# Optimization experiments

Hardware: AMD Instinct MI355X
Metric: run time of the kernel (lower is better)

The kernel has to match this reference:

```python
"""One inference step (prompt group + sample group) of a 2-layer interleaved hybrid decoder.

Layer i uses token mixer (i mod 2): 0 = gated DeltaNet (single combined input projection,
short causal conv on q/k/v, l2-normalised q/k, per-head data-dependent decay, delta-rule
recurrence evaluated in chunked WY form, gated RMSNorm, output projection); 1 = multi-scale
causal pooling mixer (four channel groups, trailing windows 2/4/8/16, mean minus token, per-group
linear map, per-channel scale). Every layer is followed by a gated ConvFFN (causal depthwise
conv of width 3 between up-projection and activation). Pre-RMSNorm, plain residual adds,
final RMSNorm. 16 learned meta tokens are prepended to prompt sequences and dropped from y_prompt.

Inputs:
  x_prompt (BATCH, SEQ, D_MODEL), x_sample (DEC_BATCH, DEC_SEQ, D_MODEL)
  state_gdn_conv (N_A, DEC_BATCH, GDN_CONV_W-1, GDN_CONV_CH)  last pre-conv q/k/v rows
  state_gdn_rec  (N_A, DEC_BATCH, GDN_HEADS, GDN_DK, GDN_DV)  delta-rule matrix state
  state_pool     (N_B, DEC_BATCH, POOL_BUF, D_MODEL)          last normed pooling-input rows
  state_ffn_conv (DEPTH, DEC_BATCH, FFN_CONV_W-1, 2*D_FF)     last up-projected ConvFFN rows
  weights (see setup_inputs)
Returns (y_prompt (BATCH, SEQ, D_MODEL), y_sample (DEC_BATCH, DEC_SEQ, D_MODEL),
  p_gdn_conv (N_A, BATCH, GDN_CONV_W-1, GDN_CONV_CH), p_gdn_rec (N_A, BATCH, GDN_HEADS, GDN_DK, GDN_DV),
  p_pool (N_B, BATCH, POOL_BUF, D_MODEL), p_ffn_conv (DEPTH, BATCH, FFN_CONV_W-1, 2*D_FF),
  s_gdn_conv, s_gdn_rec, s_pool, s_ffn_conv  (same layouts with leading DEC_BATCH))
"""
import math
import jax, jax.numpy as jnp
from jax import lax

D_MODEL = 1024
BATCH = 8
SEQ = 2048
DEPTH = 2
DEC_BATCH = 128
DEC_SEQ = 8
PAST_LEN = 16384

N_MIXERS = 2
N_A = (DEPTH + N_MIXERS - 1) // N_MIXERS
N_B = DEPTH // N_MIXERS
N_META = 16
EPS = 1e-6
GDN_HEADS = 8
GDN_DK = 128
GDN_DV = 128
GDN_KEY = GDN_HEADS * GDN_DK
GDN_VAL = GDN_HEADS * GDN_DV
GDN_CONV_CH = 2 * GDN_KEY + GDN_VAL
GDN_PROJ = GDN_CONV_CH + GDN_VAL + 2 * GDN_HEADS
GDN_CONV_W = 4
GDN_CHUNK = 64
POOL_WINDOWS = (2, 4, 8, 16)
POOL_GROUPS = 4
POOL_GW = D_MODEL // POOL_GROUPS
POOL_BUF = max(POOL_WINDOWS) - 1
D_FF = 2816
FFN_CONV_W = 3


def rmsnorm(x, w):
    xf = x.astype(jnp.float32)
    y = xf * lax.rsqrt(jnp.mean(xf * xf, axis=-1, keepdims=True) + EPS)
    return (y * w.astype(jnp.float32)).astype(x.dtype)


def l2norm(x):
    return x * lax.rsqrt(jnp.sum(x * x, axis=-1, keepdims=True) + EPS)


def causal_dwconv(prev, x, w):
    width = w.shape[0]
    L = x.shape[1]
    xcat = jnp.concatenate([prev.astype(x.dtype), x], axis=1)
    out = w[0].astype(x.dtype) * xcat[:, :L]
    for j in range(1, width):
        out = out + w[j].astype(x.dtype) * xcat[:, j:j + L]
    return out, xcat[:, L:]


def _to_blocks(t, pad, chunk):
    t = jnp.pad(t, [(0, 0), (pad, 0)] + [(0, 0)] * (t.ndim - 2))
    t = t.reshape((t.shape[0], t.shape[1] // chunk, chunk) + t.shape[2:])
    return jnp.moveaxis(t, 3, 1)


def gated_delta_rule(q, k, v, g, beta, S0, chunk):
    B, L, H, _ = q.shape
    DV = v.shape[-1]
    pad = (-L) % chunk
    q, k, v, g, beta = [_to_blocks(t.astype(jnp.float32), pad, chunk) for t in (q, k, v, g, beta)]
    G = jnp.cumsum(g, axis=-1)
    idx = jnp.arange(chunk)
    causal = idx[:, None] >= idx[None, :]
    strict = idx[:, None] > idx[None, :]
    decay = jnp.exp(jnp.where(causal, G[..., :, None] - G[..., None, :], -jnp.inf))
    kk = jnp.einsum('bhnid,bhnjd->bhnij', k, k)
    lower = jnp.where(strict, beta[..., :, None] * kk * decay, 0.0)
    eye = jnp.eye(chunk, dtype=jnp.float32)
    T = lax.linalg.triangular_solve(lower + eye, jnp.broadcast_to(eye, lower.shape),
                                    left_side=True, lower=True, unit_diagonal=True)
    U = jnp.einsum('bhnij,bhnje->bhnie', T, v * beta[..., None])
    W = jnp.einsum('bhnij,bhnjd->bhnid', T, k * (beta * jnp.exp(G))[..., None])
    A = jnp.einsum('bhnid,bhnjd->bhnij', q, k) * decay
    q_dec = q * jnp.exp(G)[..., None]
    k_dec = k * jnp.exp(G[..., -1:] - G)[..., None]
    g_tot = jnp.exp(G[..., -1])
    blocks = tuple(jnp.moveaxis(t, 2, 0) for t in (U, W, A, q_dec, k_dec, g_tot))

    def step(S, blk):
        U_c, W_c, A_c, qd_c, kd_c, gt_c = blk
        v_new = U_c - jnp.einsum('bhid,bhde->bhie', W_c, S)
        o = jnp.einsum('bhid,bhde->bhie', qd_c, S) + jnp.einsum('bhij,bhje->bhie', A_c, v_new)
        S = S * gt_c[..., None, None] + jnp.einsum('bhid,bhie->bhde', kd_c, v_new)
        return S, o

    S, o = lax.scan(step, S0.astype(jnp.float32), blocks)
    o = jnp.transpose(o, (1, 0, 3, 2, 4)).reshape(B, -1, H, DV)[:, pad:]
    return o, S


def gdn_mixer(h, conv_prev, S0, w_in, conv_w, A_log, dt_bias, norm_w, w_out, chunk):
    B, L, _ = h.shape
    proj = jnp.einsum('bld,de->ble', h, w_in)
    qkv = proj[..., :GDN_CONV_CH]
    z = proj[..., GDN_CONV_CH:GDN_CONV_CH + GDN_VAL]
    b_logit = proj[..., GDN_CONV_CH + GDN_VAL:GDN_CONV_CH + GDN_VAL + GDN_HEADS]
    a_logit = proj[..., GDN_CONV_CH + GDN_VAL + GDN_HEADS:]
    qkv_c, conv_new = causal_dwconv(conv_prev, qkv, conv_w)
    qkv_c = jax.nn.silu(qkv_c.astype(jnp.float32))
    q = qkv_c[..., :GDN_KEY].reshape(B, L, GDN_HEADS, GDN_DK)
    k = qkv_c[..., GDN_KEY:2 * GDN_KEY].reshape(B, L, GDN_HEADS, GDN_DK)
    v = qkv_c[..., 2 * GDN_KEY:].reshape(B, L, GDN_HEADS, GDN_DV)
    q = l2norm(q) * (GDN_DK ** -0.5)
    k = l2norm(k)
    beta = jax.nn.sigmoid(b_logit.astype(jnp.float32))
    g = -jnp.exp(A_log.astype(jnp.float32)) * jax.nn.softplus(
        a_logit.astype(jnp.float32) + dt_bias.astype(jnp.float32))
    o, S = gated_delta_rule(q, k, v, g, beta, S0, chunk)
    o = o * lax.rsqrt(jnp.mean(o * o, axis=-1, keepdims=True) + EPS) * norm_w.astype(jnp.float32)
    o = o * jax.nn.silu(z.astype(jnp.float32)).reshape(B, L, GDN_HEADS, GDN_DV)
    out = jnp.einsum('ble,ed->bld', o.reshape(B, L, GDN_VAL).astype(h.dtype), w_out)
    return out, conv_new, S


def pool_mixer(h, prev, start_pos, w_grp, scale):
    B, L, _ = h.shape
    hcat = jnp.concatenate([prev.astype(h.dtype), h], axis=1)
    csum = jnp.cumsum(hcat.astype(jnp.float32), axis=1)
    csum = jnp.concatenate([jnp.zeros((B, 1, D_MODEL), jnp.float32), csum], axis=1)
    off = POOL_BUF + 1
    pos = start_pos + jnp.arange(L)
    hf = h.astype(jnp.float32)
    outs = []
    for gi, win in enumerate(POOL_WINDOWS):
        lo, hi = gi * POOL_GW, (gi + 1) * POOL_GW
        wsum = csum[:, off:off + L, lo:hi] - csum[:, off - win:off - win + L, lo:hi]
        cnt = jnp.minimum(win, pos + 1).astype(jnp.float32)[None, :, None]
        pooled = wsum / cnt - hf[..., lo:hi]
        outs.append(jnp.einsum('blc,ce->ble', pooled, w_grp[gi].astype(jnp.float32)))
    out = jnp.concatenate(outs, axis=-1) * scale.astype(jnp.float32)
    return out.astype(h.dtype), hcat[:, L:]


def conv_ffn(h, prev, w_up, conv_w, conv_b, w_down):
    u = jnp.einsum('bld,df->blf', h, w_up)
    uc, buf = causal_dwconv(prev, u, conv_w)
    uc = uc + conv_b.astype(uc.dtype)
    a, b = uc[..., :D_FF], uc[..., D_FF:]
    return jnp.einsum('blf,fd->bld', jax.nn.silu(a) * b, w_down), buf


def trunk(x, gdn_conv_prev, gdn_S0, pool_prev, ffn_prev, start_pos, chunk,
          norm_mix, norm_ffn, gdn_w_in, gdn_conv_w, gdn_A_log, gdn_dt_bias, gdn_norm_w, gdn_w_out,
          pool_w, pool_scale, ffn_w_up, ffn_conv_w, ffn_conv_b, ffn_w_down, norm_final):
    conv_new, S_new, pool_new, ffn_new = [], [], [], []
    for i in range(DEPTH):
        j = i // N_MIXERS
        h = rmsnorm(x, norm_mix[i])
        if i % N_MIXERS == 0:
            m, c, S = gdn_mixer(h, gdn_conv_prev[j], gdn_S0[j], gdn_w_in[j], gdn_conv_w[j],
                                gdn_A_log[j], gdn_dt_bias[j], gdn_norm_w[j], gdn_w_out[j], chunk)
            conv_new.append(c)
            S_new.append(S)
        else:
            m, pbuf = pool_mixer(h, pool_prev[j], start_pos, pool_w[j], pool_scale[j])
            pool_new.append(pbuf)
        x = x + m.astype(x.dtype)
        h = rmsnorm(x, norm_ffn[i])
        f, fbuf = conv_ffn(h, ffn_prev[i], ffn_w_up[i], ffn_conv_w[i], ffn_conv_b[i], ffn_w_down[i])
        ffn_new.append(fbuf)
        x = x + f.astype(x.dtype)
    y = rmsnorm(x, norm_final)
    return y, jnp.stack(conv_new), jnp.stack(S_new), jnp.stack(pool_new), jnp.stack(ffn_new)


def setup_inputs(seed: int = 0) -> dict:
    key = jax.random.key(seed)
    ks = jax.random.split(key, 22)

    def nrm(k, shape, s):
        return jax.random.normal(k, shape, jnp.float32) * s

    dt = jnp.exp(jax.random.uniform(ks[12], (N_A, GDN_HEADS), jnp.float32,
                                    minval=math.log(1e-3), maxval=math.log(1e-1)))
    return {
        'x_prompt': nrm(ks[0], (BATCH, SEQ, D_MODEL), 1.0),
        'x_sample': nrm(ks[1], (DEC_BATCH, DEC_SEQ, D_MODEL), 1.0),
        'state_gdn_conv': nrm(ks[2], (N_A, DEC_BATCH, GDN_CONV_W - 1, GDN_CONV_CH), 1.0),
        'state_gdn_rec': nrm(ks[3], (N_A, DEC_BATCH, GDN_HEADS, GDN_DK, GDN_DV), GDN_DK ** -0.5),
        'state_pool': nrm(ks[4], (N_B, DEC_BATCH, POOL_BUF, D_MODEL), 1.0),
        'state_ffn_conv': nrm(ks[5], (DEPTH, DEC_BATCH, FFN_CONV_W - 1, 2 * D_FF), 1.0),
        'meta_tokens': nrm(ks[6], (N_META, D_MODEL), 1.0),
        'norm_mix': 1.0 + nrm(ks[7], (DEPTH, D_MODEL), 0.02),
        'norm_ffn': 1.0 + nrm(ks[8], (DEPTH, D_MODEL), 0.02),
        'gdn_w_in': nrm(ks[9], (N_A, D_MODEL, GDN_PROJ), D_MODEL ** -0.5),
        'gdn_conv_w': nrm(ks[10], (N_A, GDN_CONV_W, GDN_CONV_CH), GDN_CONV_W ** -0.5),
        'gdn_A_log': jnp.log(jax.random.uniform(ks[11], (N_A, GDN_HEADS), jnp.float32, minval=1.0, maxval=16.0)),
        'gdn_dt_bias': dt + jnp.log(-jnp.expm1(-dt)),
        'gdn_norm_w': 1.0 + nrm(ks[13], (N_A, GDN_DV), 0.02),
        'gdn_w_out': nrm(ks[14], (N_A, GDN_VAL, D_MODEL), GDN_VAL ** -0.5),
        'pool_w': nrm(ks[15], (N_B, POOL_GROUPS, POOL_GW, POOL_GW), POOL_GW ** -0.5),
        'pool_scale': 1.0 + nrm(ks[16], (N_B, D_MODEL), 0.05),
        'ffn_w_up': nrm(ks[17], (DEPTH, D_MODEL, 2 * D_FF), D_MODEL ** -0.5),
        'ffn_conv_w': nrm(ks[18], (DEPTH, FFN_CONV_W, 2 * D_FF), FFN_CONV_W ** -0.5),
        'ffn_conv_b': nrm(ks[19], (DEPTH, 2 * D_FF), 0.01),
        'ffn_w_down': nrm(ks[20], (DEPTH, D_FF, D_MODEL), D_FF ** -0.5),
        'norm_final': 1.0 + nrm(ks[21], (D_MODEL,), 0.02),
    }


def reference(x_prompt, x_sample, state_gdn_conv, state_gdn_rec, state_pool, state_ffn_conv,
              meta_tokens, norm_mix, norm_ffn, gdn_w_in, gdn_conv_w, gdn_A_log, gdn_dt_bias,
              gdn_norm_w, gdn_w_out, pool_w, pool_scale, ffn_w_up, ffn_conv_w, ffn_conv_b,
              ffn_w_down, norm_final):
    Bp = x_prompt.shape[0]
    dtp = x_prompt.dtype
    meta = jnp.broadcast_to(meta_tokens.astype(dtp)[None], (Bp, N_META, D_MODEL))
    xp = jnp.concatenate([meta, x_prompt], axis=1)
    zc = jnp.zeros((N_A, Bp, GDN_CONV_W - 1, GDN_CONV_CH), dtp)
    zS = jnp.zeros((N_A, Bp, GDN_HEADS, GDN_DK, GDN_DV), jnp.float32)
    zp = jnp.zeros((N_B, Bp, POOL_BUF, D_MODEL), dtp)
    zf = jnp.zeros((DEPTH, Bp, FFN_CONV_W - 1, 2 * D_FF), dtp)
    yp, p_conv, p_rec, p_pool, p_ffn = trunk(
        xp, zc, zS, zp, zf, 0, GDN_CHUNK,
        norm_mix, norm_ffn, gdn_w_in, gdn_conv_w, gdn_A_log, gdn_dt_bias, gdn_norm_w, gdn_w_out,
        pool_w, pool_scale, ffn_w_up, ffn_conv_w, ffn_conv_b, ffn_w_down, norm_final)
    y_sample, s_conv, s_rec, s_pool, s_ffn = trunk(
        x_sample, state_gdn_conv, state_gdn_rec, state_pool, state_ffn_conv, PAST_LEN,
        min(GDN_CHUNK, x_sample.shape[1]),
        norm_mix, norm_ffn, gdn_w_in, gdn_conv_w, gdn_A_log, gdn_dt_bias, gdn_norm_w, gdn_w_out,
        pool_w, pool_scale, ffn_w_up, ffn_conv_w, ffn_conv_b, ffn_w_down, norm_final)
    y_prompt = yp[:, N_META:]
    return (y_prompt, y_sample, p_conv, p_rec, p_pool, p_ffn, s_conv, s_rec, s_pool, s_ffn)
```

## Files before the change

kernel.hip:

```cpp
#include <hip/hip_runtime.h>
#include <hip/hip_cooperative_groups.h>
#include <cstdio>
#include <cstdint>
namespace cg = cooperative_groups;

#define LAS __attribute__((address_space(3)))
typedef unsigned short bf16_t;
typedef short bf16x8 __attribute__((ext_vector_type(8)));
typedef float f32x4 __attribute__((ext_vector_type(4)));
typedef float f32x2 __attribute__((ext_vector_type(2)));
typedef unsigned u32x4 __attribute__((ext_vector_type(4)));
typedef unsigned u32x2 __attribute__((ext_vector_type(2)));

constexpr int D = 1024, BATCH = 8, SEQ = 2048, NMETA = 16, LP = SEQ + NMETA  , NPROMPT = BATCH * LP  ;
constexpr int DECB = 128, DECS = 8, NSAMP = DECB * DECS  , T = NPROMPT + NSAMP  , TP = 17664  ;
constexpr int NH = 8, DK = 128, DV = 128, CONVCH = 3072, GPROJ = 4112, DFF = 2816, DFF2 = 5632;
constexpr float EPS = 1e-6f;
constexpr int NWAVES = 8, NTHREADS = 512;
#ifndef REP_G1
#define REP_G1 1
#endif
#ifndef REP_P3
#define REP_P3 1
#endif
#ifndef REP_UP
#define REP_UP 1
#endif
#ifndef REP_RN
#define REP_RN 1
#endif

constexpr size_t O_YP = 0, O_YS = O_YP + (size_t)BATCH * SEQ * D, O_PCONV = O_YS + (size_t)NSAMP * D, O_PREC = O_PCONV + (size_t)BATCH * 3 * CONVCH,
                 O_PPOOL = O_PREC + (size_t)BATCH * NH * DK * DV, O_PFFN = O_PPOOL + (size_t)BATCH * 15 * D, O_SCONV = O_PFFN + (size_t)2 * BATCH * 2 * DFF2,
                 O_SREC = O_SCONV + (size_t)DECB * 3 * CONVCH, O_SPOOL = O_SREC + (size_t)DECB * NH * DK * DV, O_SFFN = O_SPOOL + (size_t)DECB * 15 * D,
                 O_END = O_SFFN + (size_t)2 * DECB * 2 * DFF2;

constexpr size_t MiB = 1u << 20;
constexpr size_t WS_CTL = 0, WS_GT = 128 * 1024, WS_RSS = 256 * 1024  , WS_WOUT = 1 * MiB, WS_BG = 3 * MiB, WS_QKV = 5 * MiB, WS_Z = 109 * MiB, WS_R1 = 144 * MiB, WS_HB0 = 144 * MiB, WS_WIN = 179 * MiB;
constexpr size_t WS_X = 5 * MiB, WS_XB = 74 * MiB  , WS_ACT = 109 * MiB, WS_WUP = 220 * MiB, WS_WDN = 242 * MiB, WS_WP = 253 * MiB, WS_END = 256 * MiB;
constexpr int N_REC_WS = (int)((WS_END - WS_R1) / 73728);
static_assert(WS_QKV + (size_t)TP * CONVCH * 2 <= WS_Z && WS_Z + (size_t)TP * D * 2 <= WS_R1 && WS_HB0 + (size_t)TP * D * 2 <= WS_WIN && WS_WIN + (size_t)4352 * D * 2 <= WS_END, "ws map 1");
static_assert(WS_RSS + (size_t)3 * TP * 4 <= WS_WOUT && WS_X + (size_t)TP * D * 4 <= WS_XB && WS_XB + (size_t)TP * D * 2 <= WS_ACT && WS_ACT + (size_t)TP * DFF * 2 <= WS_WUP && WS_WUP + (size_t)2 * DFF2 * D * 2 <= WS_WDN && WS_WDN + (size_t)2 * D * DFF * 2 <= WS_WP && WS_WP + (size_t)D * 256 * 2 <= WS_END, "ws map 2");
static_assert((size_t)(2112 - N_REC_WS) * 73728 <= (size_t)BATCH * SEQ * D * 4, "GDN records spill into y_prompt");
constexpr int LDS_BYTES = 163840;
constexpr int LDS_MISC = 163776;
constexpr int LDS_BND = 131072;

__device__ __forceinline__ float bf2f(bf16_t b) { return __uint_as_float(((unsigned)b) << 16); }
typedef __bf16 bf16x2_t __attribute__((ext_vector_type(2)));
__device__ __forceinline__ unsigned cvt_pk_bf16(float lo, float hi) { const bf16x2_t r = __builtin_convertvector((f32x2){lo, hi}, bf16x2_t); return __builtin_bit_cast(unsigned, r); }
__device__ __forceinline__ float silu_f(float x) { return x * __builtin_amdgcn_rcpf(1.0f + __expf(-x)); }
__device__ __forceinline__ float wave_sum(float v) {
#pragma unroll
    for (int o = 1; o < 64; o <<= 1) v += __shfl_xor(v, o);
    return v;
}
__device__ __forceinline__ const float* x0_row(const float* xp, const float* xs, const float* meta, int r) {
    if (r < NPROMPT) { const int b = r / LP, t = r - b * LP; return t < NMETA ? meta + (size_t)t * D : xp + ((size_t)b * SEQ + (t - NMETA)) * D; }
    if (r < T) return xs + (size_t)(r - NPROMPT) * D;
    return nullptr;
}
__device__ __forceinline__ int fresh_tid() { int t = threadIdx.x; asm volatile("" : "+v"(t)); return t; }
template <int CTRL> __device__ __forceinline__ float dpp_r(float src) {
    return __builtin_bit_cast(float, __builtin_amdgcn_update_dpp(__builtin_bit_cast(int, src), __builtin_bit_cast(int, src), CTRL, 0xf, 0xf, false));
}
template <int CTRL> __device__ __forceinline__ float dpp_f(float old, float src) {
    return __builtin_bit_cast(float, __builtin_amdgcn_update_dpp(__builtin_bit_cast(int, old), __builtin_bit_cast(int, src), CTRL, 0xf, 0xf, false));
}

namespace pg8 {
constexpr int BM = 256, BK = 64, HALF = 128, HTB = HALF * BK * 2, STAGE_BYTES = 8 * HTB, NXCD = 8, WGM = 8;
__host__ __device__ __forceinline__ int lds_byte(int r, int c) { const int st = (r >> 4) * 2 + (c >> 5), rr = r & 15, cc = c & 31, ob = rr * 64 + cc * 2; return st * 1024 + (ob ^ (((ob >> 9) & 1) << 5)); }
__host__ __device__ __forceinline__ void stage_rc(int b, int& R, int& C) { const int st = b / 1024, sb = b % 1024, swz = sb ^ (((sb >> 9) & 1) << 5); R = (st >> 1) * 16 + swz / 64; C = (st & 1) * 32 + (swz % 64) / 2; }
__host__ __device__ __forceinline__ int perm32(int rho) { const int n = rho >> 4, i = rho & 15; return 8 * (i >> 2) + 4 * n + (i & 3); }

struct Unit { int pm, pn, q; };
struct Gemm { const bf16_t* A; const bf16_t* Bt; int lda, K; int a_colstep; };

__device__ __forceinline__ int tile_row0(int pm, bool ffn) { return ffn ? (pm < 65 ? 254 * pm : NPROMPT + 256 * (pm - 65)) : 256 * pm; }

struct StaticOrder {
    int nM, nN, nwg, G, c; bool ffn, samp;
    __device__ void init(int nM_, int nN_, int G_, int c_, bool ffn_, bool samp_ = false) { nM = ffn_ ? 65 : nM_; nN = nN_; nwg = nM * nN; G = G_; c = c_; ffn = ffn_; samp = samp_; }
    __device__ bool next(int i, Unit& u) const {
        u.q = 0;
        if (samp) { int sidx = c - nwg % G; if (sidx < 0) sidx += G; if (i > 0 || sidx >= 4 * nN) return false; u.pm = 65 + (sidx & 3); u.pn = sidx >> 2; return true; }
        const long L = (long)i * G + c; if (L >= nwg) return false;
        int wgid = (int)L; { const int q = nwg / NXCD, r = nwg % NXCD, xcd = wgid % NXCD, off = wgid / NXCD; wgid = (xcd < r ? xcd * (q + 1) : r * (q + 1) + (xcd - r) * q) + off; }
        const int nig = WGM * nN, gid = wgid / nig, fm = gid * WGM, gsz = (nM - fm) < WGM ? (nM - fm) : WGM;
        u.pm = fm + ((wgid % nig) % gsz); u.pn = (wgid % nig) / gsz; return true;
    }
};

struct TailOrder : StaticOrder {
    __device__ __forceinline__ bool next(int i, Unit& u) const {
        const int rows1 = (G / nN) < nM ? (G / nN) : nM, n1 = rows1 * nN;
        int pm = 0, pn = 0, q = 0; bool ok = true;
        if (i == 0 && c < n1) {
            int wgid = c; { const int qq = n1 / NXCD, r = n1 % NXCD, xcd = wgid % NXCD, off = wgid / NXCD; wgid = (xcd < r ? xcd * (qq + 1) : r * (qq + 1) + (xcd - r) * qq) + off; }
            const int nig = WGM * nN, gid = wgid / nig, fm = gid * WGM, gsz = (rows1 - fm) < WGM ? (rows1 - fm) : WGM;
            pm = fm + ((wgid % nig) % gsz); pn = (wgid % nig) / gsz;
        } else {
            const int idx = i == 0 ? (c - n1) : (G - n1) + (i - 1) * G + c;
            ok = idx < 2 * (nM - rows1) * nN;
            const int t = idx >> 1; pm = rows1 + t / nN; pn = t % nN; q = 1 + (idx & 1);
        }
        u.pm = pm; u.pn = pn; u.q = q; return ok;
    }
};

template <class Epi, bool ALIGN_EPI, bool SP2, class Ord = StaticOrder>
__device__ __forceinline__ void gemm_phase(LAS unsigned char* lds, const Gemm g, const Ord& S, const Epi& E) {
    const int tid = fresh_tid(), wid = __builtin_amdgcn_readfirstlane(tid >> 6), lane = tid & 63, wr = wid >> 2, wc = wid & 3, fr = lane & 15, fq = lane >> 4;
    int K_ = g.K, lda_ = g.lda, acs_ = g.a_colstep; asm volatile("" : "+s"(K_), "+s"(lda_), "+s"(acs_));
    const int K = K_, nt = K / BK, lda = lda_, acs = acs_;
    unsigned voffA[2], voffB[2];
#pragma unroll
    for (int i = 0; i < 2; ++i) { int R, C; stage_rc(tid * 16 + i * 8192, R, C); const int Rb = Epi::PERM ? ((R & ~31) + perm32(R & 31)) : R;
        voffA[i] = (unsigned)(R * lda + C) * 2u; voffB[i] = (unsigned)(Rb * K + C) * 2u; }
    const size_t kstep = (size_t)(BK * 2);
    const size_t hstepA = (size_t)HALF * lda * 2, hstepB = (size_t)HALF * K * 2;
    const size_t tstepB = 2 * hstepB;
    const unsigned ldsw = (unsigned)wid * 1024u;
    const int aoff = lds_byte(wr * 64 + fr, fq * 8), boff = lds_byte(wc * 32 + fr, fq * 8);
#define PG8_SA(b, h) (((b) * 2 + (h)) * HTB)
#define PG8_SB(b, h) ((4 + (b) * 2 + (h)) * HTB)
#define PG8_STAGE(bufoff, gbase, voff) do { _Pragma("unroll") for (int _i = 0; _i < 2; ++_i) \
        __builtin_amdgcn_global_load_lds((const unsigned*)((const char*)(gbase) + (voff)[_i]), (LAS unsigned*)(lds + (bufoff) + ldsw + _i * 8192), 16, 0, 0); } while (0)
#define PG8_LDA(dst, b, h) do { _Pragma("unroll") for (int m = 0; m < 4; ++m) _Pragma("unroll") for (int k = 0; k < 2; ++k) dst[m][k] = *(const LAS bf16x8*)(lds + PG8_SA(b, h) + aoff + m * 2048 + k * 1024); } while (0)
#define PG8_LDB(dst, b, h) do { _Pragma("unroll") for (int n = 0; n < 2; ++n) _Pragma("unroll") for (int k = 0; k < 2; ++k) dst[n][k] = *(const LAS bf16x8*)(lds + PG8_SB(b, h) + boff + n * 2048 + k * 1024); } while (0)
#define PG8_MMA(ai, bj, At, Bt) do { __builtin_amdgcn_s_setprio(1); _Pragma("unroll") for (int m = 0; m < 4; ++m) _Pragma("unroll") for (int n = 0; n < 2; ++n) _Pragma("unroll") for (int k = 0; k < 2; ++k) \
        acc[ai][bj][m][n] = __builtin_amdgcn_mfma_f32_16x16x32_bf16(Bt[n][k], At[m][k], acc[ai][bj][m][n], 0, 0, 0); __builtin_amdgcn_s_setprio(0); } while (0)
#define PG8_WAIT_V(n) asm volatile("s_waitcnt vmcnt(" #n ")" ::: "memory")
#define PG8_WAIT_L(n) asm volatile("s_waitcnt lgkmcnt(" #n ")" ::: "memory")
#define PG8_BAR __builtin_amdgcn_s_barrier()
#define PG8_SCHED __builtin_amdgcn_sched_barrier(0)
    Unit cur, nxt; int ui = 0;
    if (!S.next(0, cur)) return;
    f32x4 acc[2][2][4][2];
#pragma unroll
    for (int a = 0; a < 2; ++a)
#pragma unroll
        for (int b = 0; b < 2; ++b)
#pragma unroll
            for (int m = 0; m < 4; ++m)
#pragma unroll
                for (int n = 0; n < 2; ++n) acc[a][b][m][n] = (f32x4){0.f, 0.f, 0.f, 0.f};
    bf16x8 At[4][2], B0[2][2], B1[2][2];
#define PG8_ROW0(u) (tile_row0((u).pm, S.ffn) + ((u).q == 2 ? HALF : 0))
    const char* cA = (const char*)g.A + ((size_t)PG8_ROW0(cur) * lda + (size_t)cur.pn * acs) * 2; const char* cB = (const char*)g.Bt + (size_t)cur.pn * tstepB;
    if constexpr (SP2) {
        PG8_STAGE(PG8_SB(0, 0), cB, voffB); PG8_STAGE(PG8_SB(0, 1), cB + hstepB, voffB); PG8_STAGE(PG8_SA(0, 0), cA, voffA); PG8_STAGE(PG8_SA(0, 1), cA + hstepA, voffA);
        if (wr == 1) PG8_BAR;
        PG8_WAIT_V(2); PG8_BAR;
        PG8_STAGE(PG8_SB(1, 0), cB + kstep, voffB); PG8_STAGE(PG8_SA(1, 0), cA + kstep, voffA); PG8_STAGE(PG8_SB(1, 1), cB + hstepB + kstep, voffB);
        PG8_WAIT_V(6); PG8_BAR;
    } else {
        PG8_STAGE(PG8_SB(0, 0), cB, voffB); PG8_STAGE(PG8_SA(0, 0), cA, voffA); PG8_STAGE(PG8_SB(0, 1), cB + hstepB, voffB); PG8_STAGE(PG8_SA(0, 1), cA + hstepA, voffA);
        if (wr == 1) PG8_BAR;
        PG8_WAIT_V(4); PG8_BAR;
        PG8_STAGE(PG8_SB(1, 0), cB + kstep, voffB); PG8_STAGE(PG8_SA(1, 0), cA + kstep, voffA); PG8_STAGE(PG8_SB(1, 1), cB + hstepB + kstep, voffB);
        PG8_WAIT_V(6); PG8_BAR;
    }
    for (;;) {
        const bool has_next = S.next(ui + 1, nxt);
        const char* nA = has_next ? (const char*)g.A + ((size_t)PG8_ROW0(nxt) * lda + (size_t)nxt.pn * acs) * 2 : cA; const char* nB = has_next ? (const char*)g.Bt + (size_t)nxt.pn * tstepB : cB;
#pragma unroll 1
        for (int t = 0; t < nt; t += 2) {
            const bool last = (t == nt - 2);
            const char* a1 = cA + (size_t)(t + 1) * kstep;
            const char* a2 = last ? nA : cA + (size_t)(t + 2) * kstep; const char* b2 = last ? nB : cB + (size_t)(t + 2) * kstep;
            const char* a3 = a2 + kstep; const char* b3 = b2 + kstep;
            int full = __builtin_amdgcn_readfirstlane(cur.q == 0 ? 1 : 0); asm volatile("" : "+s"(full));
            if constexpr (SP2) {
            PG8_LDB(B0, 0, 0); PG8_LDB(B1, 0, 1); PG8_SCHED; PG8_LDA(At, 0, 0); PG8_STAGE(PG8_SA(1, 1), a1 + hstepA, voffA);
            PG8_WAIT_V(8); PG8_WAIT_L(0); PG8_BAR; PG8_MMA(0, 0, At, B0); PG8_MMA(0, 1, At, B1); PG8_BAR; PG8_SCHED;
            PG8_LDA(At, 0, 1); PG8_STAGE(PG8_SB(0, 0), b2, voffB); PG8_STAGE(PG8_SB(0, 1), b2 + hstepB, voffB); PG8_STAGE(PG8_SA(0, 0), a2, voffA);
            PG8_WAIT_V(8); PG8_WAIT_L(0); PG8_BAR; if (full) { PG8_MMA(1, 0, At, B0); PG8_MMA(1, 1, At, B1); } PG8_BAR; PG8_SCHED;
            PG8_LDB(B0, 1, 0); PG8_LDB(B1, 1, 1); PG8_SCHED; PG8_LDA(At, 1, 0); PG8_STAGE(PG8_SA(0, 1), a2 + hstepA, voffA);
            PG8_WAIT_V(8); PG8_WAIT_L(0); PG8_BAR; PG8_MMA(0, 0, At, B0); PG8_MMA(0, 1, At, B1); PG8_BAR; PG8_SCHED;
            PG8_LDA(At, 1, 1); PG8_STAGE(PG8_SB(1, 0), b3, voffB); PG8_STAGE(PG8_SB(1, 1), b3 + hstepB, voffB); PG8_STAGE(PG8_SA(1, 0), a3, voffA);
            PG8_WAIT_V(8); PG8_WAIT_L(0); PG8_BAR; if (full) { PG8_MMA(1, 0, At, B0); PG8_MMA(1, 1, At, B1); } PG8_BAR; PG8_SCHED;
            } else {
            PG8_LDB(B0, 0, 0); PG8_SCHED; PG8_LDA(At, 0, 0); PG8_STAGE(PG8_SA(1, 1), a1 + hstepA, voffA);
            PG8_WAIT_L(8); PG8_BAR; PG8_WAIT_L(0); PG8_MMA(0, 0, At, B0); PG8_BAR; PG8_SCHED;
            PG8_LDB(B1, 0, 1); PG8_STAGE(PG8_SB(0, 0), b2, voffB);
            PG8_BAR; PG8_WAIT_L(0); PG8_MMA(0, 1, At, B1); PG8_BAR;
            PG8_LDA(At, 0, 1); PG8_STAGE(PG8_SA(0, 0), a2, voffA);
            PG8_BAR; PG8_WAIT_L(0); PG8_MMA(1, 0, At, B0); PG8_BAR; PG8_SCHED;
            PG8_STAGE(PG8_SB(0, 1), b2 + hstepB, voffB);
            PG8_WAIT_V(6); PG8_BAR; PG8_MMA(1, 1, At, B1); PG8_BAR;
            PG8_LDB(B0, 1, 0); PG8_SCHED; PG8_LDA(At, 1, 0); PG8_STAGE(PG8_SA(0, 1), a2 + hstepA, voffA);
            PG8_WAIT_L(8); PG8_BAR; PG8_WAIT_L(0); PG8_MMA(0, 0, At, B0); PG8_BAR; PG8_SCHED;
            PG8_LDB(B1, 1, 1); PG8_STAGE(PG8_SB(1, 0), b3, voffB);
            PG8_BAR; PG8_WAIT_L(0); PG8_MMA(0, 1, At, B1); PG8_BAR;
            PG8_LDA(At, 1, 1); PG8_STAGE(PG8_SA(1, 0), a3, voffA);
            PG8_BAR; PG8_WAIT_L(0); PG8_MMA(1, 0, At, B0); PG8_BAR; PG8_SCHED;
            PG8_STAGE(PG8_SB(1, 1), b3 + hstepB, voffB);
            PG8_WAIT_V(6); PG8_BAR; PG8_MMA(1, 1, At, B1); PG8_BAR;
            }
        }
        if constexpr (ALIGN_EPI) { if (wr == 0) PG8_BAR; }
        E(acc, cur, PG8_ROW0(cur), wr, wc, fr, fq);
        if (!has_next) break;
#pragma unroll
        for (int a = 0; a < 2; ++a)
#pragma unroll
            for (int b = 0; b < 2; ++b)
#pragma unroll
                for (int m = 0; m < 4; ++m)
#pragma unroll
                    for (int n = 0; n < 2; ++n) acc[a][b][m][n] = (f32x4){0.f, 0.f, 0.f, 0.f};
        cur = nxt; cA = nA; cB = nB; ++ui;
        if constexpr (ALIGN_EPI) { if (wr == 1) PG8_BAR; }
    }
    PG8_WAIT_V(0);
    if constexpr (!ALIGN_EPI) { if (wr == 0) PG8_BAR; }
    PG8_BAR;
#undef PG8_ROW0
#undef PG8_SA
#undef PG8_SB
#undef PG8_STAGE
#undef PG8_LDA
#undef PG8_LDB
#undef PG8_MMA
#undef PG8_WAIT_V
#undef PG8_WAIT_L
#undef PG8_BAR
#undef PG8_SCHED
}

struct EpiQKVZ {
    static constexpr bool PERM = true;
    bf16_t* qkv; bf16_t* zb; float* bg; const float* A_log; const float* dt_bias;
    __device__ __forceinline__ void operator()(f32x4 (&acc)[2][2][4][2], const Unit& u, int row0t, int wr, int wc, int fr, int fq) const {
        if (u.pn == 16) {
            if (wc == 0 && fq < 2) {
                float nA[4], db[4];
#pragma unroll
                for (int e = 0; e < 4; ++e) { nA[e] = 0.f; db[e] = 0.f; }
#pragma unroll
                for (int ai = 0; ai < 2; ++ai)
#pragma unroll
                    for (int m = 0; m < 4; ++m) { const int r = row0t + wr * 64 + fr + ai * HALF + m * 16;
#pragma unroll
                        for (int n = 0; n < 2; ++n) { const f32x4 v = acc[ai][0][m][n]; f32x4 o;
                            if (fq == 0) {
#pragma unroll
                                for (int e = 0; e < 4; ++e) o[e] = 1.0f / (1.0f + __expf(-v[e])); }
                            else {
#pragma unroll
                                for (int e = 0; e < 4; ++e) { const int h = 4 * n + e; const float xx = v[e] + dt_bias[h]; const float sp = xx > 20.f ? xx : log1pf(__expf(xx)); o[e] = -__expf(A_log[h]) * sp; } }
                            *(f32x4*)(bg + (size_t)r * 16 + 8 * fq + 4 * n) = o; } }
            }
            return;
        }
        const int row0 = row0t + wr * 64 + fr; bf16_t* base; int ldc, colt;
        if (u.pn < 12) { base = qkv; ldc = CONVCH; colt = u.pn * BM; } else { base = zb; ldc = D; colt = (u.pn - 12) * BM; }
        const int col0 = colt + wc * 32 + 8 * fq;
#pragma unroll
        for (int ai = 0; ai < 2; ++ai)
#pragma unroll
            for (int m = 0; m < 4; ++m) { bf16_t* rowp = base + (size_t)(row0 + ai * HALF + m * 16) * ldc + col0;
#pragma unroll
                for (int bj = 0; bj < 2; ++bj) { const f32x4 v0 = acc[ai][bj][m][0], v1 = acc[ai][bj][m][1];
                    u32x4 w; w.x = cvt_pk_bf16(v0[0], v0[1]); w.y = cvt_pk_bf16(v0[2], v0[3]); w.z = cvt_pk_bf16(v1[0], v1[1]); w.w = cvt_pk_bf16(v1[2], v1[3]);
                    *(u32x4*)(rowp + bj * HALF) = w; } }
    }
};
template <bool FIRST> struct EpiRes {
    static constexpr bool PERM = true;
    const float* xp; const float* xs; const float* meta; bf16_t* xb; float* rss;
    __device__ __forceinline__ void operator()(f32x4 (&acc)[2][2][4][2], const Unit& u, int row0t, int wr, int wc, int fr, int fq) const {
        const int row0 = row0t + wr * 64 + fr, col0 = u.pn * BM + wc * 32 + 8 * fq;
#pragma unroll
        for (int ai = 0; ai < 2; ++ai) { if (ai == 1 && u.q != 0) break;
#pragma unroll
            for (int m = 0; m < 4; ++m) { const int r = row0 + ai * HALF + m * 16; bf16_t* rowp = xb + (size_t)r * D + col0;
                const float* src = FIRST ? x0_row(xp, xs, meta, r) : nullptr; float ss = 0.f;
#pragma unroll
                for (int bj = 0; bj < 2; ++bj) { f32x4 b0 = (f32x4){0.f, 0.f, 0.f, 0.f}, b1 = b0;
                    if (FIRST) { if (src) { b0 = *(const f32x4*)(src + col0 + bj * HALF); b1 = *(const f32x4*)(src + col0 + bj * HALF + 4); } }
                    else { const u32x4 w = *(const u32x4*)(rowp + bj * HALF);
                        b0 = (f32x4){__uint_as_float(w.x << 16), __uint_as_float(w.x & 0xffff0000u), __uint_as_float(w.y << 16), __uint_as_float(w.y & 0xffff0000u)};
                        b1 = (f32x4){__uint_as_float(w.z << 16), __uint_as_float(w.z & 0xffff0000u), __uint_as_float(w.w << 16), __uint_as_float(w.w & 0xffff0000u)}; }
                    const f32x4 v0 = acc[ai][bj][m][0] + b0, v1 = acc[ai][bj][m][1] + b1;
                    ss += ((v0[0] * v0[0] + v0[1] * v0[1]) + (v0[2] * v0[2] + v0[3] * v0[3])) + ((v1[0] * v1[0] + v1[1] * v1[1]) + (v1[2] * v1[2] + v1[3] * v1[3]));
                    u32x4 o; o.x = cvt_pk_bf16(v0[0], v0[1]); o.y = cvt_pk_bf16(v0[2], v0[3]); o.z = cvt_pk_bf16(v1[0], v1[1]); o.w = cvt_pk_bf16(v1[2], v1[3]);
                    *(u32x4*)(rowp + bj * HALF) = o; }
                if (rss) { ss += __shfl_xor(ss, 16); ss += __shfl_xor(ss, 32); if (fq == 0) atomicAdd(rss + r, ss); }
                if (m & 1) asm volatile("" ::: "memory"); } }
    }
};
template <bool SAMPLE> struct EpiFFNUp {
    static constexpr bool PERM = true;
    bf16_t* act; const float* cw; const float* cb; const float* st; float* outp; float* outs; LAS float* bnd; const float* rss;
    __device__ __forceinline__ void prescale_publish(f32x4 (&acc)[2][2][4][2], const float (&rs)[2][4], int wr, int wc, int fr, int fq) const {
#pragma unroll
        for (int ai = 0; ai < 2; ++ai)
#pragma unroll
            for (int m = 0; m < 4; ++m) { const float r1 = rsqrtf(rs[ai][m] * (1.f / D) + EPS);
#pragma unroll
                for (int bj = 0; bj < 2; ++bj)
#pragma unroll
                    for (int n = 0; n < 2; ++n) acc[ai][bj][m][n] = acc[ai][bj][m][n] * r1; }
        if (fr >= 14) {
#pragma unroll
            for (int ai = 0; ai < 2; ++ai)
#pragma unroll
                for (int bj = 0; bj < 2; ++bj)
#pragma unroll
                    for (int n = 0; n < 2; ++n) *(LAS f32x4*)(bnd + ((ai * 2 + wr) * 2 + (fr - 14)) * 256 + bj * 128 + wc * 32 + 8 * fq + 4 * n) = acc[ai][bj][3][n];
        }
        asm volatile("s_waitcnt lgkmcnt(0)" ::: "memory"); __builtin_amdgcn_s_barrier(); asm volatile("" ::: "memory");
    }
    template <int M_> __device__ __forceinline__ f32x4 conv4(const f32x4 c4, const f32x4 pg, const LAS float* bp, int fr, const f32x4 w0, const f32x4 w1, const f32x4 w2, const f32x4 bsv, int db) const {
        f32x4 p1, p2;
        if (M_ > 0) {
#pragma unroll
            for (int e = 0; e < 4; ++e) { p1[e] = dpp_f<0x111>(dpp_r<0x121>(pg[e]), c4[e]); p2[e] = dpp_f<0x112>(dpp_r<0x122>(pg[e]), c4[e]); }
        } else {
            const f32x4 x1 = *(const LAS f32x4*)(bp + 256), x2 = *(const LAS f32x4*)(bp + (fr & 1) * 256);
#pragma unroll
            for (int e = 0; e < 4; ++e) { p1[e] = dpp_f<0x111>(x1[e], c4[e]); p2[e] = dpp_f<0x112>(x2[e], c4[e]); }
        }
        if ((unsigned)(db + 1) < 17u) { const int d = fr - db;
#pragma unroll
            for (int e = 0; e < 4; ++e) { p1[e] = d == 0 ? 0.f : p1[e]; p2[e] = (unsigned)d < 2u ? 0.f : p2[e]; } }
        f32x4 uu = bsv + w2 * c4 + w1 * p1 + w0 * p2;
        asm volatile("" : "+v"(uu));
        return uu;
    }
    __device__ __forceinline__ void prompt(f32x4 (&acc)[2][2][4][2], const Unit& u, int row0t, int wr, int wc, int fr, int fq) const {
        const int q0 = row0t / LP, rem0 = row0t - q0 * LP;
        const int rho_b = rem0 < 2 ? -rem0 : LP - rem0;
        const int lo = u.pm == 0 ? 0 : 2;
        const unsigned rowoff0 = (unsigned)(row0t + wr * 64 + fr) * (unsigned)(DFF * 2);
        int cl = wc * 32 + 8 * fq; asm volatile("" : "+v"(cl));
        const int ca = u.pn * 128 + cl;
        if (rho_b >= lo + 1 && rho_b <= 257) {
#pragma unroll
            for (int ai = 0; ai < 2; ++ai)
#pragma unroll
                for (int m = 0; m < 4; ++m) { const int g0 = ai * HALF + wr * 64 + m * 16, d0 = rho_b - 2 - g0;
                    if (d0 >= -1 && d0 <= 15) { const int tl = fr - d0;
                        if ((unsigned)tl < 2u && g0 + fr >= lo) { float* op = outp + ((size_t)q0 * 2 + tl) * DFF2 + ca;
#pragma unroll
                            for (int bj = 0; bj < 2; ++bj)
#pragma unroll
                                for (int n = 0; n < 2; ++n) *(f32x4*)(op + bj * DFF + 4 * n) = acc[ai][bj][m][n]; } } }
        }
#pragma unroll
        for (int n = 0; n < 2; ++n) {
            const unsigned cso = (unsigned)((ca + 4 * n) * 4);
            const f32x4 w0 = *(const f32x4*)((const char*)cw + cso), w1 = *(const f32x4*)((const char*)(cw + DFF2) + cso), w2 = *(const f32x4*)((const char*)(cw + 2 * DFF2) + cso), bsv = *(const f32x4*)((const char*)cb + cso);
#pragma unroll
            for (int ai = 0; ai < 2; ++ai) {
                int ps = ai * 2 + wr - 1; ps = ps < 0 ? 0 : ps;
                const LAS float* bp = bnd + (ps * 2) * 256 + cl + 4 * n;
                const int db0 = rho_b - (ai * HALF + wr * 64);
                acc[ai][0][3][n] = conv4<3>(acc[ai][0][3][n], acc[ai][0][2][n], bp, fr, w0, w1, w2, bsv, db0 - 48);
                acc[ai][0][2][n] = conv4<2>(acc[ai][0][2][n], acc[ai][0][1][n], bp, fr, w0, w1, w2, bsv, db0 - 32);
                acc[ai][0][1][n] = conv4<1>(acc[ai][0][1][n], acc[ai][0][0][n], bp, fr, w0, w1, w2, bsv, db0 - 16);
                acc[ai][0][0][n] = conv4<0>(acc[ai][0][0][n], acc[ai][0][0][n], bp, fr, w0, w1, w2, bsv, db0);
            }
        }
        asm volatile("" ::: "memory");
        f32x4 wk[4];
        u32x2 pend[4];
#pragma unroll
        for (int step = 0; step < 4; ++step) {
            const int n = (step == 1 || step == 2) ? 1 : 0, ai = step >> 1;
            f32x4 w0, w1, w2, bsv;
            if (step != 2) { const unsigned cso = (unsigned)((DFF + ca + 4 * n) * 4);
                w0 = *(const f32x4*)((const char*)cw + cso); w1 = *(const f32x4*)((const char*)(cw + DFF2) + cso); w2 = *(const f32x4*)((const char*)(cw + 2 * DFF2) + cso); bsv = *(const f32x4*)((const char*)cb + cso);
                wk[0] = w0; wk[1] = w1; wk[2] = w2; wk[3] = bsv; }
            else { w0 = wk[0]; w1 = wk[1]; w2 = wk[2]; bsv = wk[3]; }
            int ps = ai * 2 + wr - 1; ps = ps < 0 ? 0 : ps;
            const LAS float* bp = bnd + (ps * 2) * 256 + 128 + cl + 4 * n;
            const int db0 = rho_b - (ai * HALF + wr * 64);
#define FFN_GATE_STORE(M_) do { \
                const f32x4 uu = conv4<M_>(acc[ai][1][M_][n], acc[ai][1][M_ > 0 ? M_ - 1 : 0][n], bp, fr, w0, w1, w2, bsv, db0 - 16 * M_); \
                const f32x4 ua = acc[ai][0][M_][n]; \
                u32x2 w; w.x = cvt_pk_bf16(silu_f(ua[0]) * uu[0], silu_f(ua[1]) * uu[1]); w.y = cvt_pk_bf16(silu_f(ua[2]) * uu[2], silu_f(ua[3]) * uu[3]); \
                if ((step & 1) == 0) pend[M_] = w; \
                else { u32x4 o; if (n == 1) { o.x = pend[M_].x; o.y = pend[M_].y; o.z = w.x; o.w = w.y; } else { o.x = w.x; o.y = w.y; o.z = pend[M_].x; o.w = pend[M_].y; } \
                    const unsigned off = rowoff0 + (unsigned)((ai * HALF + M_ * 16) * DFF * 2) + (unsigned)(ca * 2); \
                    if (ai == 0 && M_ == 0) { if (wr != 0 || fr >= lo) *(u32x4*)((char*)act + off) = o; } \
                    else *(u32x4*)((char*)act + off) = o; } \
                __builtin_amdgcn_sched_barrier(0); } while (0)
            FFN_GATE_STORE(3); FFN_GATE_STORE(2); FFN_GATE_STORE(1); FFN_GATE_STORE(0);
#undef FFN_GATE_STORE
        }
    }
    __device__ __forceinline__ f32x4 conv4s(const f32x4 c4, const f32x4 pv, int t, const f32x4 w0, const f32x4 w1, const f32x4 w2, const f32x4 bsv) const {
        f32x4 p1, p2;
#pragma unroll
        for (int e = 0; e < 4; ++e) { p1[e] = dpp_f<0x111>(0.f, c4[e]); p2[e] = dpp_f<0x112>(0.f, c4[e]); const float q1 = dpp_f<0x101>(0.f, pv[e]);
            p1[e] = t == 0 ? q1 : p1[e]; p2[e] = t < 2 ? pv[e] : p2[e]; }
        f32x4 uu = bsv + w2 * c4 + w1 * p1 + w0 * p2;
        asm volatile("" : "+v"(uu));
        return uu;
    }
    __device__ __forceinline__ void sample(f32x4 (&acc)[2][2][4][2], const Unit& u, int row0t, int wr, int wc, int fr, int fq) const {
        const int t = fr & 7, sql = ((row0t - NPROMPT + wr * 64) >> 3) + (fr >> 3);
        const unsigned rowoff0 = (unsigned)(row0t + wr * 64 + fr) * (unsigned)(DFF * 2);
        int cl = wc * 32 + 8 * fq; asm volatile("" : "+v"(cl));
        const int ca = u.pn * 128 + cl;
        if (t >= DECS - 2) {
#pragma unroll
            for (int ai = 0; ai < 2; ++ai)
#pragma unroll
                for (int m = 0; m < 4; ++m) { const unsigned oo = (unsigned)(((sql + 16 * ai + 2 * m) * 2 + (t - (DECS - 2))) * DFF2 + ca) * 4u;
#pragma unroll
                    for (int bj = 0; bj < 2; ++bj)
#pragma unroll
                        for (int n = 0; n < 2; ++n) *(f32x4*)((char*)outs + oo + (unsigned)((bj * DFF + 4 * n) * 4)) = acc[ai][bj][m][n]; }
            asm volatile("" ::: "memory");
        }
        const unsigned stoff = (unsigned)((sql * 2 + (t & 1)) * DFF2 + ca) * 4u;
#pragma unroll
        for (int n = 0; n < 2; ++n) {
            const unsigned cso = (unsigned)((ca + 4 * n) * 4);
            const f32x4 w0 = *(const f32x4*)((const char*)cw + cso), w1 = *(const f32x4*)((const char*)(cw + DFF2) + cso), w2 = *(const f32x4*)((const char*)(cw + 2 * DFF2) + cso), bsv = *(const f32x4*)((const char*)cb + cso);
#pragma unroll
            for (int ai = 0; ai < 2; ++ai) {
#pragma unroll
                for (int mp = 0; mp < 4; mp += 2) {
                    f32x4 pv[2];
#pragma unroll
                    for (int k = 0; k < 2; ++k) { pv[k] = (f32x4){0.f, 0.f, 0.f, 0.f}; if (t < 2) pv[k] = *(const f32x4*)((const char*)st + stoff + (unsigned)(((16 * ai + 2 * (mp + k)) * 2 * DFF2 + 4 * n) * 4)); }
#pragma unroll
                    for (int k = 0; k < 2; ++k) acc[ai][0][mp + k][n] = conv4s(acc[ai][0][mp + k][n], pv[k], t, w0, w1, w2, bsv);
                    __builtin_amdgcn_sched_barrier(0);
                }
            }
        }
        asm volatile("" ::: "memory");
        f32x4 wk[4];
        u32x2 pend[4];
#pragma unroll
        for (int step = 0; step < 4; ++step) {
            const int n = (step == 1 || step == 2) ? 1 : 0, ai = step >> 1;
            f32x4 w0, w1, w2, bsv;
            if (step != 2) { const unsigned cso = (unsigned)((DFF + ca + 4 * n) * 4);
                w0 = *(const f32x4*)((const char*)cw + cso); w1 = *(const f32x4*)((const char*)(cw + DFF2) + cso); w2 = *(const f32x4*)((const char*)(cw + 2 * DFF2) + cso); bsv = *(const f32x4*)((const char*)cb + cso);
                wk[0] = w0; wk[1] = w1; wk[2] = w2; wk[3] = bsv; }
            else { w0 = wk[0]; w1 = wk[1]; w2 = wk[2]; bsv = wk[3]; }
#pragma unroll
            for (int mp = 0; mp < 4; mp += 2) {
            f32x4 pv[2];
#pragma unroll
            for (int k = 0; k < 2; ++k) { pv[k] = (f32x4){0.f, 0.f, 0.f, 0.f}; if (t < 2) pv[k] = *(const f32x4*)((const char*)st + stoff + (unsigned)(((16 * ai + 2 * (mp + k)) * 2 * DFF2 + DFF + 4 * n) * 4)); }
#pragma unroll
            for (int k = 0; k < 2; ++k) { const int m = mp + k;
                const f32x4 uu = conv4s(acc[ai][1][m][n], pv[k], t, w0, w1, w2, bsv);
                const f32x4 ua = acc[ai][0][m][n];
                u32x2 w; w.x = cvt_pk_bf16(silu_f(ua[0]) * uu[0], silu_f(ua[1]) * uu[1]); w.y = cvt_pk_bf16(silu_f(ua[2]) * uu[2], silu_f(ua[3]) * uu[3]);
                if ((step & 1) == 0) pend[m] = w;
                else { u32x4 o; if (n == 1) { o.x = pend[m].x; o.y = pend[m].y; o.z = w.x; o.w = w.y; } else { o.x = w.x; o.y = w.y; o.z = pend[m].x; o.w = pend[m].y; }
                    *(u32x4*)((char*)act + rowoff0 + (unsigned)((ai * HALF + m * 16) * DFF * 2) + (unsigned)(ca * 2)) = o; }
                __builtin_amdgcn_sched_barrier(0);
            }
            }
        }
    }
    __device__ __forceinline__ void operator()(f32x4 (&acc)[2][2][4][2], const Unit& u, int row0t, int wr, int wc, int fr, int fq) const {
        asm volatile("" : "+v"(fr), "+v"(fq));
        {
            float rs[2][4];
#pragma unroll
            for (int ai = 0; ai < 2; ++ai)
#pragma unroll
                for (int m = 0; m < 4; ++m) rs[ai][m] = rss[row0t + ai * HALF + wr * 64 + m * 16 + fr];
            prescale_publish(acc, rs, wr, wc, fr, fq);
        }
        if constexpr (!SAMPLE) prompt(acc, u, row0t, wr, wc, fr, fq); else sample(acc, u, row0t, wr, wc, fr, fq);
    }
};
}


#define MFMA16(a, b, c) __builtin_amdgcn_mfma_f32_16x16x32_bf16(a, b, c, 0, 0, 0)
constexpr int NCHUNK = 33, NITEM_P = BATCH * NCHUNK * NH  , REC_BYTES = 73728;
constexpr int REC_WN = 0, REC_QD = 16384, REC_KDT = 32768, REC_AM = 49152, REC_U = 57344, REC_DMA = 57344;
__device__ __forceinline__ float row16_sum(float v) {
    v += dpp_f<0xB1>(0.f, v); v += dpp_f<0x4E>(0.f, v); v += dpp_f<0x124>(0.f, v); v += dpp_f<0x128>(0.f, v); return v;
}
__device__ __forceinline__ bf16x8 pack8(const f32x4 a, const f32x4 b) {
    u32x4 w; w.x = cvt_pk_bf16(a[0], a[1]); w.y = cvt_pk_bf16(a[2], a[3]); w.z = cvt_pk_bf16(b[0], b[1]); w.w = cvt_pk_bf16(b[2], b[3]); return __builtin_bit_cast(bf16x8, w);
}
constexpr int P2_QN = 0, P2_KN = 17408, P2_VBT = 34816, P2_KBT = 53248, P2_LF = 71680, P2_TF = 89088, P2_TB = 106496, P2_XS = 115712, P2_G = 118784, LS = 68;

struct PrepRaw { u32x4 x[2][5]; float gi, be; };
__device__ __forceinline__ void gdn_prep_load(PrepRaw& R, int item, int b0, const bf16_t* qkv, const float* bg, int tid) {
    const int h = item & 7, c = (item >> 3) % NCHUNK, b = b0 + (item >> 3) / NCHUNK;
    const int tbase = 64 * c - 48, cc = tid & 15, i0 = (tid >> 4) * 2;
#pragma unroll
    for (int part = 0; part < 2; ++part)
#pragma unroll
        for (int j = 0; j < 5; ++j) { const int t = tbase + i0 - 3 + j;
            R.x[part][j] = (t >= 0) ? *(const u32x4*)(qkv + (size_t)(b * LP + t) * CONVCH + part * 1024 + h * 128 + 8 * cc) : (u32x4){0u, 0u, 0u, 0u}; }
    R.gi = 0.f; R.be = 0.f;
    if (tid < 64) { const int t = tbase + tid; if (t >= 0) { const float* p = bg + (size_t)(b * LP + t) * 16; R.gi = p[8 + h]; R.be = p[h]; } }
}
__device__ __forceinline__ void gdn_prep_item(LAS unsigned char* lds, int item, int b0, PrepRaw& R, int next_item, const bf16_t* qkv, const float* bg, const float* gconv_w, unsigned char* rec, float* gtarr) {
    const int tid = fresh_tid(), lane = tid & 63, wave = __builtin_amdgcn_readfirstlane(tid >> 6), g = lane >> 4, l15 = lane & 15;
    const int h = item & 7;
    LAS float* Gs = (LAS float*)(lds + P2_G); LAS float* Bs = Gs + 64; LAS float* EG = Gs + 128; LAS float* DKs = Gs + 192;
    LAS float* Lf = (LAS float*)(lds + P2_LF); LAS float* Tf = (LAS float*)(lds + P2_TF); LAS float* Xs = (LAS float*)(lds + P2_XS);
    u32x4 xv[5];
    { const int c = (item >> 3) % NCHUNK, b = b0 + (item >> 3) / NCHUNK, tbase = 64 * c - 48, cc = tid & 15, i0 = (tid >> 4) * 2;
#pragma unroll
      for (int j = 0; j < 5; ++j) { const int t = tbase + i0 - 3 + j; xv[j] = (t >= 0) ? *(const u32x4*)(qkv + (size_t)(b * LP + t) * CONVCH + 2048 + h * 128 + 8 * cc) : (u32x4){0u, 0u, 0u, 0u}; } }
    if (wave == 0) {
        float G = R.gi;
#pragma unroll
        for (int o = 1; o < 64; o <<= 1) { const float v = __shfl_up(G, o); if (lane >= o) G += v; }
        const float Gl = __shfl(G, 63);
        Gs[lane] = G; Bs[lane] = R.be; EG[lane] = __expf(G); DKs[lane] = __expf(Gl - G);
        if (lane == 0) gtarr[item] = __expf(Gl);
    }
    for (int i = tid; i < 64 * LS; i += NTHREADS) Tf[i] = 0.f;
    __syncthreads();
    {
        const int cc = tid & 15, i0 = (tid >> 4) * 2;
        const float be0 = Bs[i0], be1 = Bs[i0 + 1], eg0 = EG[i0], eg1 = EG[i0 + 1];
#pragma unroll
        for (int part = 0; part < 3; ++part) {
            const int col = part * 1024 + h * 128 + 8 * cc;
            float y0[8], y1[8];
#pragma unroll
            for (int e = 0; e < 8; ++e) { y0[e] = 0.f; y1[e] = 0.f; }
#pragma unroll
            for (int j = 0; j < 5; ++j) { const u32x4 v = part < 2 ? R.x[part < 2 ? part : 0][j] : xv[j]; const unsigned vv[4] = {v.x, v.y, v.z, v.w}; float x[8];
#pragma unroll
                for (int e = 0; e < 4; ++e) { x[2 * e] = __uint_as_float(vv[e] << 16); x[2 * e + 1] = __uint_as_float(vv[e] & 0xffff0000u); }
                if (j < 4) { const f32x4 wa = *(const f32x4*)(gconv_w + j * CONVCH + col), wb = *(const f32x4*)(gconv_w + j * CONVCH + col + 4);
#pragma unroll
                    for (int e = 0; e < 8; ++e) y0[e] += (e < 4 ? wa[e] : wb[e - 4]) * x[e]; }
                if (j > 0) { const f32x4 wa = *(const f32x4*)(gconv_w + (j - 1) * CONVCH + col), wb = *(const f32x4*)(gconv_w + (j - 1) * CONVCH + col + 4);
#pragma unroll
                    for (int e = 0; e < 8; ++e) y1[e] += (e < 4 ? wa[e] : wb[e - 4]) * x[e]; } }
            float s0 = 0.f, s1 = 0.f;
#pragma unroll
            for (int e = 0; e < 8; ++e) { y0[e] = silu_f(y0[e]); y1[e] = silu_f(y1[e]); s0 += y0[e] * y0[e]; s1 += y1[e] * y1[e]; }
            if (part < 2) {
                s0 = row16_sum(s0); s1 = row16_sum(s1);
                float sc0 = rsqrtf(s0 + EPS), sc1 = rsqrtf(s1 + EPS); if (part == 0) { sc0 *= 0.08838834764831845f; sc1 *= 0.08838834764831845f; }
#pragma unroll
                for (int e = 0; e < 8; ++e) { y0[e] *= sc0; y1[e] *= sc1; }
                LAS unsigned char* img = lds + (part == 0 ? P2_QN : P2_KN);
                u32x4 w0, w1; w0.x = cvt_pk_bf16(y0[0], y0[1]); w0.y = cvt_pk_bf16(y0[2], y0[3]); w0.z = cvt_pk_bf16(y0[4], y0[5]); w0.w = cvt_pk_bf16(y0[6], y0[7]);
                w1.x = cvt_pk_bf16(y1[0], y1[1]); w1.y = cvt_pk_bf16(y1[2], y1[3]); w1.z = cvt_pk_bf16(y1[4], y1[5]); w1.w = cvt_pk_bf16(y1[6], y1[7]);
                *(LAS u32x4*)(img + (i0 * 136 + 8 * cc) * 2) = w0; *(LAS u32x4*)(img + ((i0 + 1) * 136 + 8 * cc) * 2) = w1;
                if (part == 1) {
                    const float f0 = be0 * eg0, f1 = be1 * eg1;
#pragma unroll
                    for (int e = 0; e < 8; ++e) *(LAS unsigned*)(lds + P2_KBT + ((8 * cc + e) * 72 + i0) * 2) = cvt_pk_bf16(y0[e] * f0, y1[e] * f1);
                }
            } else {
#pragma unroll
                for (int e = 0; e < 8; ++e) *(LAS unsigned*)(lds + P2_VBT + ((8 * cc + e) * 72 + i0) * 2) = cvt_pk_bf16(y0[e] * be0, y1[e] * be1);
            }
            __builtin_amdgcn_sched_barrier(0);
        }
    }
    if (next_item >= 0) gdn_prep_load(R, next_item, b0, qkv, bg, tid);
    __syncthreads();
    {
        const f32x4 z4 = (f32x4){0.f, 0.f, 0.f, 0.f};
        {
            const int ta = wave >> 1;
#pragma unroll
            for (int q = 0; q < 2; ++q) { const int tb = 2 * (wave & 1) + q; f32x4 acc = z4;
#pragma unroll
                for (int s = 0; s < 4; ++s) { const bf16x8 af = *(const LAS bf16x8*)(lds + P2_KN + ((16 * ta + l15) * 136 + 32 * s + 8 * g) * 2), bfr = *(const LAS bf16x8*)(lds + P2_KN + ((16 * tb + l15) * 136 + 32 * s + 8 * g) * 2);
                    acc = MFMA16(af, bfr, acc); }
                const int j = 16 * tb + l15; const float Gj = Gs[j];
#pragma unroll
                for (int r = 0; r < 4; ++r) { const int i = 16 * ta + 4 * g + r; Lf[i * LS + j] = (i > j) ? Bs[i] * acc[r] * __expf(Gs[i] - Gj) : 0.f; } }
        }
        {
            const int rt = wave >> 1, s = wave & 1; f32x4 a0 = z4, a1 = z4;
#pragma unroll
            for (int ks = 0; ks < 4; ++ks) { const bf16x8 qf = *(const LAS bf16x8*)(lds + P2_QN + ((16 * rt + l15) * 136 + 32 * ks + 8 * g) * 2);
                const bf16x8 k0 = *(const LAS bf16x8*)(lds + P2_KN + ((32 * s + l15) * 136 + 32 * ks + 8 * g) * 2), k1 = *(const LAS bf16x8*)(lds + P2_KN + ((32 * s + 16 + l15) * 136 + 32 * ks + 8 * g) * 2);
                a0 = MFMA16(k0, qf, a0); a1 = MFMA16(k1, qf, a1); }
            const int i = 16 * rt + l15; const float Gi = Gs[i];
#pragma unroll
            for (int r = 0; r < 4; ++r) { const int ia = 32 * s + 4 * g + r, ib = ia + 16;
                a0[r] = (i >= ia) ? a0[r] * __expf(Gi - Gs[ia]) : 0.f; a1[r] = (i >= ib) ? a1[r] * __expf(Gi - Gs[ib]) : 0.f; }
            *(bf16x8*)(rec + REC_AM + ((rt * 2 + s) * 64 + lane) * 16) = pack8(a0, a1);
        }
    }
    __syncthreads();
    if (tid < 64) { const int blk = tid >> 4, cidx = tid & 15; float x[16];
#pragma unroll
        for (int i = 0; i < 16; ++i) x[i] = (i == cidx) ? 1.f : 0.f;
#pragma unroll
        for (int i = 1; i < 16; ++i) { float a = 0.f; const LAS float* row = Lf + (16 * blk + i) * LS + 16 * blk;
#pragma unroll
            for (int j4 = 0; j4 < (i + 3) / 4; ++j4) { const f32x4 l4 = *(const LAS f32x4*)(row + 4 * j4);
#pragma unroll
                for (int e = 0; e < 4; ++e) if (4 * j4 + e < i) a += l4[e] * x[4 * j4 + e]; }
            if (i > cidx) x[i] = -a; }
#pragma unroll
        for (int i = 0; i < 16; ++i) Tf[(16 * blk + i) * LS + 16 * blk + cidx] = x[i];
    }
    __syncthreads();
#pragma unroll 1
    for (int k = 1; k < 4; ++k) {
        const int ntask = (4 - k) * 64;
        if (tid < ntask) { const int bi = tid >> 6, r = (tid >> 2) & 15, cq = tid & 3, a = bi + k; f32x4 X = (f32x4){0.f, 0.f, 0.f, 0.f};
            for (int m = bi; m < a; ++m)
#pragma unroll
                for (int j4 = 0; j4 < 4; ++j4) { const f32x4 l4 = *(const LAS f32x4*)(Lf + (16 * a + r) * LS + 16 * m + 4 * j4);
#pragma unroll
                    for (int e = 0; e < 4; ++e) X += l4[e] * *(const LAS f32x4*)(Tf + (16 * m + 4 * j4 + e) * LS + 16 * bi + 4 * cq); }
            *(LAS f32x4*)(Xs + bi * 256 + r * 16 + 4 * cq) = X; }
        __syncthreads();
        if (tid < ntask) { const int bi = tid >> 6, r = (tid >> 2) & 15, cq = tid & 3, a = bi + k; f32x4 v = (f32x4){0.f, 0.f, 0.f, 0.f};
#pragma unroll
            for (int j4 = 0; j4 < 4; ++j4) { const f32x4 t4 = *(const LAS f32x4*)(Tf + (16 * a + r) * LS + 16 * a + 4 * j4);
#pragma unroll
                for (int e = 0; e < 4; ++e) v += t4[e] * *(const LAS f32x4*)(Xs + bi * 256 + (4 * j4 + e) * 16 + 4 * cq); }
            *(LAS f32x4*)(Tf + (16 * a + r) * LS + 16 * bi + 4 * cq) = -v; }
        __syncthreads();
    }
    for (int i = tid; i < 64 * 16; i += NTHREADS) { const int r = i >> 4, c4 = (i & 15) * 4; const f32x4 t4 = *(const LAS f32x4*)(Tf + r * LS + c4);
        u32x2 w; w.x = cvt_pk_bf16(t4[0], t4[1]); w.y = cvt_pk_bf16(t4[2], t4[3]); *(LAS u32x2*)(lds + P2_TB + (r * 72 + c4) * 2) = w; }
    __syncthreads();
    {
        const f32x4 z4 = (f32x4){0.f, 0.f, 0.f, 0.f};
#pragma unroll
        for (int rt = 0; rt < 4; ++rt) { f32x4 acc = z4;
#pragma unroll
            for (int s = 0; s < 2; ++s) { const bf16x8 tf = *(const LAS bf16x8*)(lds + P2_TB + ((16 * rt + l15) * 72 + 32 * s + 8 * g) * 2), vf = *(const LAS bf16x8*)(lds + P2_VBT + ((16 * wave + l15) * 72 + 32 * s + 8 * g) * 2);
                acc = MFMA16(tf, vf, acc); }
            u32x2 w; w.x = cvt_pk_bf16(acc[0], acc[1]); w.y = cvt_pk_bf16(acc[2], acc[3]);
            *(u32x2*)(rec + REC_U + ((rt * 8 + wave) * 64 + lane) * 8) = w; }
        const int rt = wave >> 1;
#pragma unroll
        for (int q = 0; q < 2; ++q) { const int s2 = 2 * (wave & 1) + q; f32x4 a0 = z4, a1 = z4;
#pragma unroll
            for (int s = 0; s < 2; ++s) { const bf16x8 tf = *(const LAS bf16x8*)(lds + P2_TB + ((16 * rt + l15) * 72 + 32 * s + 8 * g) * 2);
                const bf16x8 k0 = *(const LAS bf16x8*)(lds + P2_KBT + ((32 * s2 + l15) * 72 + 32 * s + 8 * g) * 2), k1 = *(const LAS bf16x8*)(lds + P2_KBT + ((32 * s2 + 16 + l15) * 72 + 32 * s + 8 * g) * 2);
                a0 = MFMA16(k0, tf, a0); a1 = MFMA16(k1, tf, a1); }
            *(bf16x8*)(rec + REC_WN + ((rt * 4 + s2) * 64 + lane) * 16) = pack8(-a0, -a1); }
    }
#pragma unroll
    for (int q = 0; q < 2; ++q) { const int task = tid + q * NTHREADS, fragi = task >> 6, ln = task & 63, lg = ln >> 4, l = ln & 15;
        const int rt = fragi >> 2, s2 = fragi & 3, i = 16 * rt + l; const float e = EG[i];
        const u32x2 lo = *(const LAS u32x2*)(lds + P2_QN + (i * 136 + 32 * s2 + 4 * lg) * 2), hi = *(const LAS u32x2*)(lds + P2_QN + (i * 136 + 32 * s2 + 16 + 4 * lg) * 2);
        const unsigned vv[4] = {lo.x, lo.y, hi.x, hi.y}; u32x4 w; unsigned ww[4];
#pragma unroll
        for (int k2 = 0; k2 < 4; ++k2) ww[k2] = cvt_pk_bf16(__uint_as_float(vv[k2] << 16) * e, __uint_as_float(vv[k2] & 0xffff0000u) * e);
        w.x = ww[0]; w.y = ww[1]; w.z = ww[2]; w.w = ww[3];
        *(u32x4*)(rec + REC_QD + (fragi * 64 + ln) * 16) = w; }
#pragma unroll
    for (int q = 0; q < 2; ++q) { const int task = tid + q * NTHREADS, fragi = task >> 6, ln = task & 63, lg = ln >> 4, l = ln & 15;
        const int dt = fragi >> 1, s = fragi & 1, dk = 16 * dt + l; float v[8];
#pragma unroll
        for (int j = 0; j < 8; ++j) { const int i = 32 * s + 4 * lg + (j & 3) + 16 * (j >> 2); v[j] = bf2f(*(const LAS bf16_t*)(lds + P2_KN + (i * 136 + dk) * 2)) * DKs[i]; }
        u32x4 w; w.x = cvt_pk_bf16(v[0], v[1]); w.y = cvt_pk_bf16(v[2], v[3]); w.z = cvt_pk_bf16(v[4], v[5]); w.w = cvt_pk_bf16(v[6], v[7]);
        *(u32x4*)(rec + REC_KDT + (fragi * 64 + ln) * 16) = w; }
    __syncthreads();
}

constexpr int P3_BUF = 0, P3_OST = 114688, P3_OSTB = 16896, P3_RSS = 148480, P3_RSSB = 2048, P3_NW = 152576;
static_assert(P3_NW + 512 <= LDS_MISC, "scan LDS map");
__device__ __forceinline__ void gdn_scan_finalize(LAS unsigned char* lds, int cf, int b, int h, int tid, const u32x4 z0, const u32x4 z1, bf16_t* zb, const float* gnorm_w) {
    const int i = tid >> 3, seg = tid & 7, t = 64 * cf - 48 + i;
    LAS unsigned char* ost = lds + P3_OST + (cf & 1) * P3_OSTB;
    const u32x2 o0 = *(const LAS u32x2*)(ost + (i * 132 + 16 * seg) * 2), o1 = *(const LAS u32x2*)(ost + (i * 132 + 16 * seg + 4) * 2),
                o2 = *(const LAS u32x2*)(ost + (i * 132 + 16 * seg + 8) * 2), o3 = *(const LAS u32x2*)(ost + (i * 132 + 16 * seg + 12) * 2);
    const unsigned oo[8] = {o0.x, o0.y, o1.x, o1.y, o2.x, o2.y, o3.x, o3.y};
    float of[16]; float ss = 0.f;
#pragma unroll
    for (int k2 = 0; k2 < 8; ++k2) { of[2 * k2] = __uint_as_float(oo[k2] << 16); of[2 * k2 + 1] = __uint_as_float(oo[k2] & 0xffff0000u); ss += of[2 * k2] * of[2 * k2] + of[2 * k2 + 1] * of[2 * k2 + 1]; }
    ss += dpp_f<0xB1>(0.f, ss); ss += dpp_f<0x4E>(0.f, ss); ss += __shfl_xor(ss, 4);
    if (t >= 0) {
        const float rstd = rsqrtf(ss * (1.f / DV) + EPS);
        bf16_t* zr = zb + (size_t)(b * LP + t) * D + h * 128 + 16 * seg;
        const unsigned zz[8] = {z0.x, z0.y, z0.z, z0.w, z1.x, z1.y, z1.z, z1.w};
        const LAS float* nw = (const LAS float*)(lds + P3_NW) + 16 * seg; unsigned res[8];
#pragma unroll
        for (int k2 = 0; k2 < 8; ++k2) { const float za = __uint_as_float(zz[k2] << 16), zc = __uint_as_float(zz[k2] & 0xffff0000u);
            res[k2] = cvt_pk_bf16(of[2 * k2] * rstd * nw[2 * k2] * silu_f(za), of[2 * k2 + 1] * rstd * nw[2 * k2 + 1] * silu_f(zc)); }
        *(u32x4*)zr = (u32x4){res[0], res[1], res[2], res[3]}; *(u32x4*)(zr + 8) = (u32x4){res[4], res[5], res[6], res[7]};
    }
}
template <class RecFn>
__device__ __forceinline__ void gdn_scan(LAS unsigned char* lds, int bh, int b0, RecFn rec_of, const float* gtarr, bf16_t* zb, const float* gnorm_w, float* Sout) {
    const int tid = fresh_tid(), lane = tid & 63, wave = __builtin_amdgcn_readfirstlane(tid >> 6), g = lane >> 4, l15 = lane & 15;
    const int b = bh >> 3, h = bh & 7, bl = b - b0;
    const f32x4 z4 = (f32x4){0.f, 0.f, 0.f, 0.f};
    const u32x4 zu = (u32x4){0u, 0u, 0u, 0u};
    f32x4 S[8];
#pragma unroll
    for (int dt = 0; dt < 8; ++dt) S[dt] = z4;
    u32x2 Un[4]; float gtn; u32x4 zn0 = zu, zn1 = zu, zp0 = zu, zp1 = zu;
    const int zi = tid >> 3, zseg = tid & 7;
    if (tid < DV) ((LAS float*)(lds + P3_NW))[tid] = gnorm_w[tid];
    {
        const unsigned char* rec = rec_of((bl * NCHUNK + 0) * 8 + h);
#pragma unroll
        for (int pz = 0; pz < 7; ++pz) { const int piece = wave + 8 * pz; __builtin_amdgcn_global_load_lds((const unsigned*)(rec + piece * 1024 + lane * 16), (LAS unsigned*)(lds + P3_BUF + piece * 1024), 16, 0, 0); }
#pragma unroll
        for (int rt = 0; rt < 4; ++rt) Un[rt] = *(const u32x2*)(rec + REC_U + ((rt * 8 + wave) * 64 + lane) * 8);
        gtn = gtarr[(bl * NCHUNK + 0) * 8 + h];
        { const int t = -48 + zi; if (t >= 0) { const bf16_t* zr = zb + (size_t)(b * LP + t) * D + h * 128 + 16 * zseg; zn0 = *(const u32x4*)zr; zn1 = *(const u32x4*)(zr + 8); } }
    }
    asm volatile("s_waitcnt vmcnt(0)" ::: "memory");
    __syncthreads();
#pragma unroll 1
    for (int c = 0; c < NCHUNK; ++c) {
        LAS unsigned char* buf = lds + P3_BUF + (c & 1) * REC_DMA;
        u32x2 Uc[4];
#pragma unroll
        for (int rt = 0; rt < 4; ++rt) Uc[rt] = Un[rt];
        const float gt = gtn;
        const u32x4 zf0 = zp0, zf1 = zp1;
        zp0 = zn0; zp1 = zn1;
        if (c + 1 < NCHUNK) {
            const unsigned char* rec = rec_of((bl * NCHUNK + c + 1) * 8 + h); LAS unsigned char* nb = lds + P3_BUF + ((c + 1) & 1) * REC_DMA;
#pragma unroll
            for (int pz = 0; pz < 7; ++pz) { const int piece = wave + 8 * pz; __builtin_amdgcn_global_load_lds((const unsigned*)(rec + piece * 1024 + lane * 16), (LAS unsigned*)(nb + piece * 1024), 16, 0, 0); }
#pragma unroll
            for (int rt = 0; rt < 4; ++rt) Un[rt] = *(const u32x2*)(rec + REC_U + ((rt * 8 + wave) * 64 + lane) * 8);
            gtn = gtarr[(bl * NCHUNK + c + 1) * 8 + h];
            { const int t = 64 * (c + 1) - 48 + zi; const bf16_t* zr = zb + (size_t)(b * LP + t) * D + h * 128 + 16 * zseg; zn0 = *(const u32x4*)zr; zn1 = *(const u32x4*)(zr + 8); }
        }
        if (c > 0) gdn_scan_finalize(lds, c - 1, b, h, tid, zf0, zf1, zb, gnorm_w);
        bf16x8 Sb[4];
#pragma unroll
        for (int s2 = 0; s2 < 4; ++s2) Sb[s2] = pack8(S[2 * s2], S[2 * s2 + 1]);
#define LDF(off) (*(const LAS bf16x8*)(buf + (off) + lane * 16))
#define PIN8(f) asm volatile("" : "+v"(f[0]), "+v"(f[1]), "+v"(f[2]), "+v"(f[3]), "+v"(f[4]), "+v"(f[5]), "+v"(f[6]), "+v"(f[7])); __builtin_amdgcn_sched_barrier(0)
        f32x4 av[4], ao[4];
        bf16x8 fa[8], fb[8];
#pragma unroll
        for (int s2 = 0; s2 < 4; ++s2) { fa[s2] = LDF(REC_WN + (0 * 4 + s2) * 1024); fa[4 + s2] = LDF(REC_QD + (0 * 4 + s2) * 1024); }
#pragma unroll
        for (int rt = 0; rt < 4; ++rt) {
            av[rt] = (f32x4){__uint_as_float(Uc[rt].x << 16), __uint_as_float(Uc[rt].x & 0xffff0000u), __uint_as_float(Uc[rt].y << 16), __uint_as_float(Uc[rt].y & 0xffff0000u)};
            ao[rt] = z4;
            bf16x8 (&cur)[8] = (rt & 1) ? fb : fa; bf16x8 (&nxt)[8] = (rt & 1) ? fa : fb;
            if (rt < 3) {
#pragma unroll
                for (int s2 = 0; s2 < 4; ++s2) { nxt[s2] = LDF(REC_WN + ((rt + 1) * 4 + s2) * 1024); nxt[4 + s2] = LDF(REC_QD + ((rt + 1) * 4 + s2) * 1024); }
            } else {
#pragma unroll
                for (int q = 0; q < 8; ++q) nxt[q] = LDF(REC_AM + q * 1024);
            }
            PIN8(cur);
#pragma unroll
            for (int s2 = 0; s2 < 4; ++s2) { av[rt] = MFMA16(cur[s2], Sb[s2], av[rt]); ao[rt] = MFMA16(cur[4 + s2], Sb[s2], ao[rt]); }
            __builtin_amdgcn_sched_barrier(0);
        }
        bf16x8 Vb[2];
#pragma unroll
        for (int s = 0; s < 2; ++s) Vb[s] = pack8(av[2 * s], av[2 * s + 1]);
#pragma unroll
        for (int q = 0; q < 8; ++q) fb[q] = LDF(REC_KDT + q * 1024);
        PIN8(fa);
#pragma unroll
        for (int rt = 0; rt < 4; ++rt)
#pragma unroll
            for (int s = 0; s < 2; ++s) ao[rt] = MFMA16(fa[rt * 2 + s], Vb[s], ao[rt]);
        __builtin_amdgcn_sched_barrier(0);
#pragma unroll
        for (int q = 0; q < 8; ++q) fa[q] = LDF(REC_KDT + (8 + q) * 1024);
        PIN8(fb);
#pragma unroll
        for (int dt = 0; dt < 4; ++dt) { S[dt] = S[dt] * gt;
#pragma unroll
            for (int s = 0; s < 2; ++s) S[dt] = MFMA16(fb[dt * 2 + s], Vb[s], S[dt]); }
        __builtin_amdgcn_sched_barrier(0);
        PIN8(fa);
#pragma unroll
        for (int dt = 4; dt < 8; ++dt) { S[dt] = S[dt] * gt;
#pragma unroll
            for (int s = 0; s < 2; ++s) S[dt] = MFMA16(fa[(dt - 4) * 2 + s], Vb[s], S[dt]); }
#undef LDF
#undef PIN8
        { LAS unsigned char* ost = lds + P3_OST + (c & 1) * P3_OSTB;
#pragma unroll
          for (int rt = 0; rt < 4; ++rt)
#pragma unroll
            for (int r = 0; r < 4; ++r) { const int i = 16 * rt + 4 * g + r; const float v = ao[rt][r];
                *(LAS bf16_t*)(ost + (i * 132 + 16 * wave + l15) * 2) = (bf16_t)(cvt_pk_bf16(v, 0.f) & 0xffffu); } }
        asm volatile("s_waitcnt vmcnt(0)" ::: "memory");
        __syncthreads();
    }
    gdn_scan_finalize(lds, NCHUNK - 1, b, h, tid, zp0, zp1, zb, gnorm_w);
#pragma unroll
    for (int dt = 0; dt < 8; ++dt)
#pragma unroll
        for (int r = 0; r < 4; ++r) Sout[(size_t)(16 * dt + 4 * g + r) * DV + 16 * wave + l15] = S[dt][r];
    __syncthreads();
}

constexpr int PS_QS = 0, PS_KS = 4096, PS_VS = 8192, PS_OS = 12288, PS_B = 16384, PS_SST = 16512;
__device__ __forceinline__ void gdn_sample_item(LAS unsigned char* lds, int item, const bf16_t* qkv, const float* bg, const float* gconv_w, const float* st_gconv, const float* st_grec, bf16_t* zb, const float* gnorm_w, float* srec) {
    const int tid = fresh_tid(), lane = tid & 63, wave = __builtin_amdgcn_readfirstlane(tid >> 6);
    const int sb = item >> 3, h = item & 7, rowbase = NPROMPT + sb * DECS;
    LAS float* qs = (LAS float*)(lds + PS_QS); LAS float* ks = (LAS float*)(lds + PS_KS); LAS float* vs = (LAS float*)(lds + PS_VS); LAS float* os = (LAS float*)(lds + PS_OS);
    LAS float* bs = (LAS float*)(lds + PS_B); LAS float* eas = bs + 8; LAS float* Sst = (LAS float*)(lds + PS_SST);
    const int cq = tid >> 4, dki = tid & 15;
    const float* S0 = st_grec + ((size_t)sb * NH + h) * DK * DV;
#pragma unroll
    for (int rr = 0; rr < 8; ++rr) { const int dk = (tid >> 5) + 16 * rr, c4 = 4 * (tid & 31); *(LAS f32x4*)(Sst + dk * 132 + c4) = *(const f32x4*)(S0 + (size_t)dk * DV + c4); }
    for (int task = tid; task < 768; task += NTHREADS) { const int ch = task % 384, half = task / 384, part = ch >> 7, colq = part * 1024 + h * 128 + (ch & 127);
        LAS float* dst = (part == 0 ? qs : part == 1 ? ks : vs) + (ch & 127);
        const float w0 = gconv_w[colq], w1 = gconv_w[CONVCH + colq], w2 = gconv_w[2 * CONVCH + colq], w3 = gconv_w[3 * CONVCH + colq];
        const int tb = 4 * half; float xm[3];
#pragma unroll
        for (int j = 0; j < 3; ++j) { const int tt = tb - 3 + j; xm[j] = tt >= 0 ? bf2f(qkv[(size_t)(rowbase + tt) * CONVCH + colq]) : st_gconv[((size_t)sb * 3 + (3 + tt)) * CONVCH + colq]; }
#pragma unroll
        for (int i = 0; i < 4; ++i) { const float xc = bf2f(qkv[(size_t)(rowbase + tb + i) * CONVCH + colq]);
            const float y = w0 * xm[0] + w1 * xm[1] + w2 * xm[2] + w3 * xc; xm[0] = xm[1]; xm[1] = xm[2]; xm[2] = xc; dst[(tb + i) * 128] = silu_f(y); } }
    if (tid < 8) { const float* b2 = bg + (size_t)(rowbase + tid) * 16; bs[tid] = b2[h]; eas[tid] = __expf(b2[8 + h]); }
    __syncthreads();
    if (tid < 256) { const int vec = tid >> 4, part = tid & 15; LAS float* vp = (vec < 8 ? qs + vec * 128 : ks + (vec - 8) * 128) + 8 * part;
        const f32x4 a = *(LAS f32x4*)vp, b = *(LAS f32x4*)(vp + 4);
        float ss = (a.x * a.x + a.y * a.y) + (a.z * a.z + a.w * a.w) + (b.x * b.x + b.y * b.y) + (b.z * b.z + b.w * b.w);
        ss = row16_sum(ss);
        float sc = rsqrtf(ss + EPS); if (vec < 8) sc *= 0.08838834764831845f;
        *(LAS f32x4*)vp = a * sc; *(LAS f32x4*)(vp + 4) = b * sc; }
    float Sr[4][8];
#pragma unroll
    for (int cc = 0; cc < 4; ++cc)
#pragma unroll
        for (int j = 0; j < 8; ++j) Sr[cc][j] = Sst[(8 * dki + j) * 132 + cq + 32 * cc];
    __syncthreads();
#pragma unroll 1
    for (int tt = 0; tt < DECS; ++tt) {
        const float a = eas[tt], be = bs[tt];
        const f32x4 k0 = *(const LAS f32x4*)(ks + tt * 128 + 8 * dki), k1 = *(const LAS f32x4*)(ks + tt * 128 + 8 * dki + 4);
        const f32x4 q0 = *(const LAS f32x4*)(qs + tt * 128 + 8 * dki), q1 = *(const LAS f32x4*)(qs + tt * 128 + 8 * dki + 4);
#pragma unroll
        for (int cc = 0; cc < 4; ++cc) { float part = 0.f;
#pragma unroll
            for (int j = 0; j < 8; ++j) { Sr[cc][j] *= a; part += (j < 4 ? k0[j] : k1[j - 4]) * Sr[cc][j]; }
            part = row16_sum(part);
            const float uu = be * (vs[tt * 128 + cq + 32 * cc] - part); float po = 0.f;
#pragma unroll
            for (int j = 0; j < 8; ++j) { Sr[cc][j] += (j < 4 ? k0[j] : k1[j - 4]) * uu; po += (j < 4 ? q0[j] : q1[j - 4]) * Sr[cc][j]; }
            po = row16_sum(po);
            if (dki == 0) os[tt * 128 + cq + 32 * cc] = po; }
    }
#pragma unroll
    for (int cc = 0; cc < 4; ++cc)
#pragma unroll
        for (int j = 0; j < 8; ++j) Sst[(8 * dki + j) * 132 + cq + 32 * cc] = Sr[cc][j];
    __syncthreads();
    { const int tt = wave; const float o0 = os[tt * 128 + lane], o1 = os[tt * 128 + 64 + lane];
      const float rstd = rsqrtf(wave_sum(o0 * o0 + o1 * o1) * (1.f / DV) + EPS);
      bf16_t* zr = zb + (size_t)(rowbase + tt) * D + h * 128;
      const float z0 = bf2f(zr[lane]), z1 = bf2f(zr[64 + lane]);
      zr[lane] = (bf16_t)(cvt_pk_bf16(o0 * rstd * gnorm_w[lane] * silu_f(z0), 0.f) & 0xffffu); zr[64 + lane] = (bf16_t)(cvt_pk_bf16(o1 * rstd * gnorm_w[64 + lane] * silu_f(z1), 0.f) & 0xffffu); }
    float* So = srec + ((size_t)sb * NH + h) * DK * DV;
#pragma unroll
    for (int rr = 0; rr < 8; ++rr) { const int dk = (tid >> 5) + 16 * rr, c4 = 4 * (tid & 31); *(f32x4*)(So + (size_t)dk * DV + c4) = *(const LAS f32x4*)(Sst + dk * 132 + c4); }
    __syncthreads();
}

#define XB_TMO      128
#define XB_XCNT(j)  (256  + 64 * (j))
#define XB_XSUB(j)  (1280 + 64 * (j))
#define XB_XGEN(j)  (2304 + 64 * (j))
#define XB_TOP      3328
#define XB_TOPGEN   3392
#define XCD_BAR_WORDS 3456
#define XB_SPIN_CAP (1u << 20)
__device__ __forceinline__ unsigned xb_ld(unsigned* p)              { return __hip_atomic_load(p, __ATOMIC_RELAXED, __HIP_MEMORY_SCOPE_AGENT); }
__device__ __forceinline__ unsigned xb_add(unsigned* p, unsigned v) { return __hip_atomic_fetch_add(p, v, __ATOMIC_RELAXED, __HIP_MEMORY_SCOPE_AGENT); }
__device__ __forceinline__ unsigned xb_xcc_id() { return (unsigned)__builtin_amdgcn_s_getreg((3 << 11) | 20) & 0xFu; }
#define XB_SPIN(cond, bar) do { unsigned _sp = 0; while (cond) { __builtin_amdgcn_s_sleep(1); \
    if ((++_sp & 255u) == 0u) { if (xb_ld(&(bar)[XB_TMO])) break; if (_sp > XB_SPIN_CAP) { atomicAdd(&(bar)[XB_TMO], 1u); break; } } } } while (0)
struct XcdBarrier { unsigned* bar; unsigned x; volatile LAS unsigned* st; };
__device__ __forceinline__ XcdBarrier xcd_barrier_post(unsigned* bar, volatile LAS unsigned* st) {
    XcdBarrier b; b.bar = bar; b.x = xb_xcc_id(); b.st = st;
    if (threadIdx.x == 0) (void)xb_add(&bar[XB_XCNT(b.x)], 1u);
    return b;
}
__device__ __forceinline__ void xcd_barrier_complete(unsigned* bar, unsigned x, unsigned& nloc, unsigned& nx) {
    const unsigned G = gridDim.x * gridDim.y * gridDim.z;
    unsigned sum, cnt, mine, sp = 0u;
    for (;;) {
        sum = 0u; cnt = 0u; mine = 0u;
#pragma unroll
        for (unsigned j = 0; j < 16; ++j) { const unsigned c = xb_ld(&bar[XB_XCNT(j)]); sum += c; cnt += (c > 0u) ? 1u : 0u; mine = (j == x) ? c : mine; }
        if (sum == G) break;
        __builtin_amdgcn_s_sleep(1);
        if ((++sp & 255u) == 0u) { if (xb_ld(&bar[XB_TMO])) break; if (sp > XB_SPIN_CAP) { atomicAdd(&bar[XB_TMO], 1u); break; } }
    }
    nloc = mine > 0u ? mine : 1u; nx = cnt > 0u ? cnt : 1u;
}
__device__ __forceinline__ void xcd_barrier(const XcdBarrier& b) {
    asm volatile("s_waitcnt vmcnt(0)" ::: "memory");
    __syncthreads();
    if (threadIdx.x == 0) {
        unsigned* bar = b.bar;
        unsigned bx_ = (unsigned)__builtin_amdgcn_readfirstlane((int)xb_xcc_id()); asm volatile("" : "+s"(bx_));
        __builtin_amdgcn_s_waitcnt(0);
        unsigned nloc = b.st[0], nx = b.st[1];
        if (nloc == 0u) { xcd_barrier_complete(bar, bx_, nloc, nx); b.st[0] = nloc; b.st[1] = nx; }
        const unsigned old = xb_add(&bar[XB_XSUB(bx_)], 1u);
        const unsigned gen = old / nloc;
        if (old + 1u == (gen + 1u) * nloc) {
            __builtin_amdgcn_fence(__ATOMIC_RELEASE, "agent");
            asm volatile("s_waitcnt vmcnt(0)" ::: "memory");
            const unsigned og = xb_add(&bar[XB_TOP], 1u);
            const unsigned tg = og / nx;
            if (og + 1u == (tg + 1u) * nx) xb_add(&bar[XB_TOPGEN], 1u);
            else XB_SPIN(xb_ld(&bar[XB_TOPGEN]) == tg, bar);
            __builtin_amdgcn_fence(__ATOMIC_ACQUIRE, "agent");
            xb_add(&bar[XB_XGEN(bx_)], 1u);
            asm volatile("s_waitcnt vmcnt(0)" ::: "memory");
        } else {
            XB_SPIN(xb_ld(&bar[XB_XGEN(bx_)]) == gen, bar);
            __builtin_amdgcn_fence(__ATOMIC_ACQUIRE, "agent");
            asm volatile("s_waitcnt vmcnt(0)" ::: "memory");
        }
    }
    __syncthreads();
}

__device__ __forceinline__ void transpose_item(const float* W, int ldn, int K, bf16_t* WT, int dst_row0, const float* rowscale, LAS float* scr, int kb, int n0, int lane, const float* kscale = nullptr) {
    const int k0 = 64 * kb;
#pragma unroll 8
    for (int i = 0; i < 32; ++i) { const int kk = 2 * i + (lane >> 5); scr[kk * 33 + (lane & 31)] = W[(size_t)(k0 + kk) * ldn + n0 + (lane & 31)]; }
    asm volatile("s_waitcnt lgkmcnt(0)" ::: "memory");
    const int c = lane & 7;
    float ks[8];
#pragma unroll
    for (int e = 0; e < 8; ++e) ks[e] = kscale ? kscale[k0 + 8 * c + e] : 1.0f;
#pragma unroll
    for (int j = 0; j < 4; ++j) { const int n = (lane >> 3) + 8 * j; const LAS float* s = scr + (8 * c) * 33 + n; const float sc = rowscale ? rowscale[dst_row0 + n] : 1.0f;
        u32x4 o; o.x = cvt_pk_bf16(s[0 * 33] * sc * ks[0], s[1 * 33] * sc * ks[1]); o.y = cvt_pk_bf16(s[2 * 33] * sc * ks[2], s[3 * 33] * sc * ks[3]); o.z = cvt_pk_bf16(s[4 * 33] * sc * ks[4], s[5 * 33] * sc * ks[5]); o.w = cvt_pk_bf16(s[6 * 33] * sc * ks[6], s[7 * 33] * sc * ks[7]);
        *(u32x4*)(WT + (size_t)(dst_row0 + n) * K + k0 + 8 * c) = o; }
    asm volatile("s_waitcnt lgkmcnt(0)" ::: "memory");
}


__device__ __forceinline__ unsigned char* gdn_rec(unsigned char* ws, float* out, int slot) {
    return slot < N_REC_WS ? ws + WS_R1 + (size_t)slot * REC_BYTES : (unsigned char*)out + (size_t)(slot - N_REC_WS) * REC_BYTES;
}
__device__ __forceinline__ void gdn_all(LAS unsigned char* lds, const XcdBarrier& xbar, const int G, const int bx, unsigned char* ws, float* out, const bf16_t* qkv, const float* bg, const float* gconv_w,
                                        float* gtarr, bf16_t* zb, const float* gnorm_w, const float* st_gconv, const float* st_grec) {
    {
        { PrepRaw R; if (bx < NITEM_P) gdn_prep_load(R, bx, 0, qkv, bg, fresh_tid());
          for (int item = bx; item < NITEM_P; item += G) gdn_prep_item(lds, item, 0, R, item + G < NITEM_P ? item + G : -1, qkv, bg, gconv_w, gdn_rec(ws, out, item), gtarr); }
        {
            const int tid = fresh_tid();
            const int gt = bx * NTHREADS + tid, NGT = G * NTHREADS;
            for (int i = gt; i < (BATCH + DECB) * 3 * CONVCH; i += NGT) { const int c = i % CONVCH, j = (i / CONVCH) % 3, seq = i / (3 * CONVCH);
                if (seq < BATCH) out[O_PCONV + ((size_t)seq * 3 + j) * CONVCH + c] = bf2f(qkv[(size_t)(seq * LP + LP - 3 + j) * CONVCH + c]);
                else { const int sb = seq - BATCH; out[O_SCONV + ((size_t)sb * 3 + j) * CONVCH + c] = bf2f(qkv[(size_t)(NPROMPT + sb * DECS + DECS - 3 + j) * CONVCH + c]); } }
        }
    }
    xcd_barrier(xbar);
    {
        auto rec_of = [=](int slot) -> const unsigned char* { return gdn_rec(ws, out, slot); };
        if (bx < 64) gdn_scan(lds, bx, 0, rec_of, gtarr, zb, gnorm_w, out + O_PREC + (size_t)bx * DK * DV);
        else for (int it = bx - 64; it < DECB * NH; it += G - 64) gdn_sample_item(lds, it, qkv, bg, gconv_w, st_gconv, st_grec, zb, gnorm_w, out + O_SREC);
    }
    xcd_barrier(xbar);
}

struct Params {
    const float* in[22];
    float* out; unsigned char* ws;
};

__device__ __forceinline__ void rownorm_to_bf16(const float* xrow, const float* w, bf16_t* orow, int lane) {
    const f32x4* xr = (const f32x4*)xrow + lane; const f32x4* wr4 = (const f32x4*)w + lane;
    f32x4 v[4]; float s = 0.f;
#pragma unroll
    for (int j = 0; j < 4; ++j) { v[j] = xr[64 * j]; s += (v[j].x * v[j].x + v[j].y * v[j].y) + (v[j].z * v[j].z + v[j].w * v[j].w); }
    const float rstd = rsqrtf(wave_sum(s) * (1.f / D) + EPS);
    unsigned long long* o8 = (unsigned long long*)orow + lane;
#pragma unroll
    for (int j = 0; j < 4; ++j) { const f32x4 ww = wr4[64 * j]; const f32x4 h = v[j] * rstd * ww;
        o8[64 * j] = (unsigned long long)cvt_pk_bf16(h.x, h.y) | ((unsigned long long)cvt_pk_bf16(h.z, h.w) << 32); }
}

template <int WIN, int RUN> __device__ __forceinline__ void pool_run(const bf16_t* xb, const float* rss1, const float* nmw, bf16_t* pb, int r0, int t0, int c) {
    constexpr int NB = WIN - 1, NR = NB + RUN;
    u32x4 raw[NR]; float rsv[NR];
#pragma unroll
    for (int q = 0; q < NR; ++q) { raw[q] = (u32x4){0u, 0u, 0u, 0u}; rsv[q] = 0.f;
        if (q >= NB || t0 + q - NB >= 0) { raw[q] = *(const u32x4*)(xb + (size_t)(r0 + q - NB) * D + c); rsv[q] = rss1[r0 + q - NB]; } }
    float w8[8]; { const f32x4 a = *(const f32x4*)(nmw + c), b = *(const f32x4*)(nmw + c + 4); w8[0] = a[0]; w8[1] = a[1]; w8[2] = a[2]; w8[3] = a[3]; w8[4] = b[0]; w8[5] = b[1]; w8[6] = b[2]; w8[7] = b[3]; }
#define POOL_H(dst, q_) do { const float _rs = rsqrtf(rsv[q_] * (1.f / D) + EPS); const unsigned _vv[4] = {raw[q_].x, raw[q_].y, raw[q_].z, raw[q_].w}; \
        _Pragma("unroll") for (int _e = 0; _e < 4; ++_e) { dst[2 * _e] = __uint_as_float(_vv[_e] << 16) * _rs * w8[2 * _e]; dst[2 * _e + 1] = __uint_as_float(_vv[_e] & 0xffff0000u) * _rs * w8[2 * _e + 1]; } } while (0)
    float acc8[8];
#pragma unroll
    for (int e = 0; e < 8; ++e) acc8[e] = 0.f;
#pragma unroll
    for (int q = NB - 1; q >= 0; --q) { float h8[8]; POOL_H(h8, q);
#pragma unroll
        for (int e = 0; e < 8; ++e) acc8[e] += h8[e]; }
#pragma unroll
    for (int k = 0; k < RUN; ++k) { const int t = t0 + k;
        float h8[8]; POOL_H(h8, NB + k);
#pragma unroll
        for (int e = 0; e < 8; ++e) acc8[e] += h8[e];
        const int cnt = WIN < t + 1 ? WIN : t + 1; const float inv = 1.0f / (float)cnt;
        u32x4 w; w.x = cvt_pk_bf16(acc8[0] * inv - h8[0], acc8[1] * inv - h8[1]); w.y = cvt_pk_bf16(acc8[2] * inv - h8[2], acc8[3] * inv - h8[3]);
        w.z = cvt_pk_bf16(acc8[4] * inv - h8[4], acc8[5] * inv - h8[5]); w.w = cvt_pk_bf16(acc8[6] * inv - h8[6], acc8[7] * inv - h8[7]);
        *(u32x4*)(pb + (size_t)(r0 + k) * D + c) = w;
        { float o8[8]; POOL_H(o8, k);
#pragma unroll
          for (int e = 0; e < 8; ++e) acc8[e] -= o8[e]; }
    }
#undef POOL_H
}

template <int WIN> __device__ __forceinline__ void pool_sample(const bf16_t* xb, const float* rss1, const float* nmw, const float* st_pool, bf16_t* pb, int r, int c) {
    const int sq = (r - NPROMPT) >> 3, t = (r - NPROMPT) & 7;
    float w8[8]; { const f32x4 a = *(const f32x4*)(nmw + c), b = *(const f32x4*)(nmw + c + 4); w8[0] = a[0]; w8[1] = a[1]; w8[2] = a[2]; w8[3] = a[3]; w8[4] = b[0]; w8[5] = b[1]; w8[6] = b[2]; w8[7] = b[3]; }
    float acc8[8], h8[8];
#pragma unroll
    for (int e = 0; e < 8; ++e) { acc8[e] = 0.f; h8[e] = 0.f; }
#pragma unroll
    for (int j = 0; j < WIN; ++j) {
        const int tt = t - j;
        if (j < 8 && tt >= 0) { const u32x4 v = *(const u32x4*)(xb + (size_t)(r - j) * D + c); const float rs = rsqrtf(rss1[r - j] * (1.f / D) + EPS); const unsigned vv[4] = {v.x, v.y, v.z, v.w};
#pragma unroll
            for (int e = 0; e < 4; ++e) { const float a = __uint_as_float(vv[e] << 16) * rs * w8[2 * e], b = __uint_as_float(vv[e] & 0xffff0000u) * rs * w8[2 * e + 1];
                acc8[2 * e] += a; acc8[2 * e + 1] += b; if (j == 0) { h8[2 * e] = a; h8[2 * e + 1] = b; } } }
        else { const float* sp = st_pool + ((size_t)sq * 15 + (15 + tt)) * D + c; const f32x4 a = *(const f32x4*)sp, b = *(const f32x4*)(sp + 4);
#pragma unroll
            for (int e = 0; e < 4; ++e) { acc8[e] += a[e]; acc8[4 + e] += b[e]; } }
    }
    const float inv = 1.0f / (float)WIN;
    u32x4 w; w.x = cvt_pk_bf16(acc8[0] * inv - h8[0], acc8[1] * inv - h8[1]); w.y = cvt_pk_bf16(acc8[2] * inv - h8[2], acc8[3] * inv - h8[3]);
    w.z = cvt_pk_bf16(acc8[4] * inv - h8[4], acc8[5] * inv - h8[5]); w.w = cvt_pk_bf16(acc8[6] * inv - h8[6], acc8[7] * inv - h8[7]);
    *(u32x4*)(pb + (size_t)r * D + c) = w;
}

__global__ void __launch_bounds__(NTHREADS, 2) fwd_megakernel(Params p) {
    extern __shared__ __attribute__((aligned(16))) unsigned char lds_raw[];
    LAS unsigned char* lds = (LAS unsigned char*)lds_raw;
    cg::grid_group grid = cg::this_grid();
    if (threadIdx.x < 2) ((volatile LAS unsigned*)(lds + LDS_MISC))[threadIdx.x] = 0u;
    __syncthreads();
    const XcdBarrier xbar = xcd_barrier_post((unsigned*)(p.ws + WS_CTL) + 1024, (volatile LAS unsigned*)(lds + LDS_MISC));
#define GRID_SYNC() xcd_barrier(xbar)
    const int G = gridDim.x, bx = blockIdx.x, NGW = G * NWAVES;
#define PHASE_IDS() const int tid = fresh_tid(), lane = tid & 63, wave = __builtin_amdgcn_readfirstlane(tid >> 6), gw = bx * NWAVES + wave; (void)lane; (void)gw
    unsigned char* ws = p.ws;
    const float* x_prompt = p.in[0]; const float* x_sample = p.in[1]; const float* st_gconv = p.in[2]; const float* st_grec = p.in[3]; const float* st_pool = p.in[4]; const float* st_ffn = p.in[5];
    const float* meta = p.in[6]; const float* norm_mix = p.in[7]; const float* norm_ffn = p.in[8]; const float* w_in = p.in[9]; const float* gconv_w = p.in[10]; const float* A_log = p.in[11];
    const float* dt_bias = p.in[12]; const float* gnorm_w = p.in[13]; const float* w_out = p.in[14]; const float* pool_w = p.in[15]; const float* pool_scale = p.in[16]; const float* w_up = p.in[17];
    const float* fconv_w = p.in[18]; const float* fconv_b = p.in[19]; const float* w_down = p.in[20]; const float* norm_final = p.in[21];
    float* out = p.out;
    bf16_t* Win_t = (bf16_t*)(ws + WS_WIN); bf16_t* Wout_t = (bf16_t*)(ws + WS_WOUT); float* bg = (float*)(ws + WS_BG); bf16_t* hb0 = (bf16_t*)(ws + WS_HB0); bf16_t* xb = (bf16_t*)(ws + WS_XB); float* rss = (float*)(ws + WS_RSS);
    bf16_t* qkv = (bf16_t*)(ws + WS_QKV); bf16_t* zb = (bf16_t*)(ws + WS_Z); float* gtarr = (float*)(ws + WS_GT);
    bf16_t* actb = (bf16_t*)(ws + WS_ACT); bf16_t* Wup_t = (bf16_t*)(ws + WS_WUP); bf16_t* Wdn_t = (bf16_t*)(ws + WS_WDN); bf16_t* Wp_t = (bf16_t*)(ws + WS_WP);
    bf16_t* pb = actb;

    {
        PHASE_IDS();
        for (int i = bx * NTHREADS + tid; i < 3 * TP; i += G * NTHREADS) rss[i] = 0.f;
        LAS float* scr = (LAS float*)(lds + wave * 16384);
        constexpr int I_IN = 16 * 128, I_OUT = 16 * 32, I_X = 16;
        for (int it = gw; it < I_IN + I_OUT + I_X; it += NGW) {
            if (it < I_IN) { const int kb = it / 128, nb = it % 128; transpose_item(w_in, GPROJ, D, Win_t, 32 * nb, nullptr, scr, kb, 32 * nb, lane); }
            else if (it < I_IN + I_OUT) { const int r = it - I_IN, kb = r / 32, nb = r % 32; transpose_item(w_out, D, D, Wout_t, 32 * nb, nullptr, scr, kb, 32 * nb, lane); }
            else { const int kb = it - I_IN - I_OUT, k0 = 64 * kb;
#pragma unroll 8
                for (int i = 0; i < 32; ++i) { const int kk = 2 * i + (lane >> 5), n = lane & 31; scr[kk * 33 + n] = n < 16 ? w_in[(size_t)(k0 + kk) * GPROJ + 4096 + n] : 0.f; }
                asm volatile("s_waitcnt lgkmcnt(0)" ::: "memory");
                const int c = lane & 7;
#pragma unroll
                for (int j = 0; j < 4; ++j) { const int n = (lane >> 3) + 8 * j; const LAS float* sp = scr + (8 * c) * 33 + n;
                    u32x4 o; o.x = cvt_pk_bf16(sp[0 * 33], sp[1 * 33]); o.y = cvt_pk_bf16(sp[2 * 33], sp[3 * 33]); o.z = cvt_pk_bf16(sp[4 * 33], sp[5 * 33]); o.w = cvt_pk_bf16(sp[6 * 33], sp[7 * 33]);
                    *(u32x4*)(Win_t + (size_t)(4096 + n) * D + k0 + 8 * c) = o; }
                asm volatile("s_waitcnt lgkmcnt(0)" ::: "memory"); }
        }
        const f32x4* nw4 = (const f32x4*)norm_mix + lane;
        f32x4 nv[4], nv2[4];
        { const float* xrow = x0_row(x_prompt, x_sample, meta, gw);
#pragma unroll
            for (int j = 0; j < 4; ++j) nv[j] = xrow ? ((const f32x4*)xrow + lane)[64 * j] : (f32x4){0.f, 0.f, 0.f, 0.f}; }
        { const float* xrow = gw + NGW < TP ? x0_row(x_prompt, x_sample, meta, gw + NGW) : nullptr;
#pragma unroll
            for (int j = 0; j < 4; ++j) nv2[j] = xrow ? ((const f32x4*)xrow + lane)[64 * j] : (f32x4){0.f, 0.f, 0.f, 0.f}; }
        for (int r = gw; r < TP; r += NGW) {
            f32x4 v[4];
#pragma unroll
            for (int j = 0; j < 4; ++j) { v[j] = nv[j]; nv[j] = nv2[j]; }
            if (r + 2 * NGW < TP) { const float* xrow = x0_row(x_prompt, x_sample, meta, r + 2 * NGW);
#pragma unroll
                for (int j = 0; j < 4; ++j) nv2[j] = xrow ? ((const f32x4*)xrow + lane)[64 * j] : (f32x4){0.f, 0.f, 0.f, 0.f}; }
            float ssq = 0.f;
#pragma unroll
            for (int j = 0; j < 4; ++j) ssq += (v[j].x * v[j].x + v[j].y * v[j].y) + (v[j].z * v[j].z + v[j].w * v[j].w);
            const float rstd = rsqrtf(wave_sum(ssq) * (1.f / D) + EPS);
            unsigned long long* o8 = (unsigned long long*)(hb0 + (size_t)r * D) + lane;
#pragma unroll
            for (int j = 0; j < 4; ++j) { const f32x4 h = v[j] * rstd * nw4[64 * j];
                o8[64 * j] = (unsigned long long)cvt_pk_bf16(h.x, h.y) | ((unsigned long long)cvt_pk_bf16(h.z, h.w) << 32); }
        }
    }
    GRID_SYNC();

    {
        pg8::Gemm g{hb0, Win_t, D, D, 0}; pg8::StaticOrder S; S.init(69, 17, G, bx, false);
        pg8::EpiQKVZ E{qkv, zb, bg, A_log, dt_bias};
        for (int rep = 0; rep < REP_G1; ++rep) pg8::gemm_phase<pg8::EpiQKVZ, true, true>(lds, g, S, E);
    }
    GRID_SYNC();

    gdn_all(lds, xbar, G, bx, ws, out, qkv, bg, gconv_w, gtarr, zb, gnorm_w, st_gconv, st_grec);

    {
        PHASE_IDS();
        LAS float* scr = (LAS float*)(lds + wave * 16384);
        constexpr int I_UP = 16 * 176, I_DN = 44 * 32, I_P = 4 * 8;
        constexpr int NIT = 2 * I_UP + 2 * I_DN + 4 * I_P;
        for (int it = gw; it < NIT; it += NGW) {
            int r = it;
            if (r < 2 * I_UP) { const int l = r / I_UP; r -= l * I_UP; const int kb = r / 176, nb = r % 176, n0 = 32 * nb;
                const int bj = n0 / DFF, rem = n0 - bj * DFF, pnn = rem >> 7, c0 = rem & 127;
                transpose_item(w_up + (size_t)l * D * DFF2, DFF2, D, Wup_t + (size_t)l * DFF2 * D, pnn * 256 + bj * 128 + c0, nullptr, scr, kb, n0, lane, norm_ffn + l * D); continue; }
            r -= 2 * I_UP;
            if (r < 2 * I_DN) { const int l = r / I_DN; r -= l * I_DN; const int kb = r / 32, nb = r % 32;
                transpose_item(w_down + (size_t)l * DFF * D, D, DFF, Wdn_t + (size_t)l * D * DFF, 32 * nb, nullptr, scr, kb, 32 * nb, lane); continue; }
            r -= 2 * I_DN;
            { const int gi = r / I_P; r -= gi * I_P; const int kb = r / 8, nb = r % 8;
              transpose_item(pool_w + (size_t)gi * 256 * 256, 256, 256, Wp_t + (size_t)gi * 256 * 256, 32 * nb, pool_scale + gi * 256, scr, kb, 32 * nb, lane); }
        }
        __syncthreads();
    }
    {
        pg8::Gemm g{zb, Wout_t, D, D, 0}; pg8::TailOrder S; S.init(69, 4, G, bx, false);
        pg8::EpiRes<true> E{x_prompt, x_sample, meta, xb, rss};
        pg8::gemm_phase<pg8::EpiRes<true>, true, true, pg8::TailOrder>(lds, g, S, E);
    }
    GRID_SYNC();

    for (int layer = 0; layer < 2; ++layer) {
        {
            pg8::Gemm g{xb, Wup_t + (size_t)layer * DFF2 * D, D, D, 0}; pg8::StaticOrder S; S.init(69, 22, G, bx, true);
            pg8::EpiFFNUp<false> E{actb, fconv_w + (size_t)layer * 3 * DFF2, fconv_b + (size_t)layer * DFF2, st_ffn + (size_t)layer * DECB * 2 * DFF2,
                            out + O_PFFN + (size_t)layer * BATCH * 2 * DFF2, out + O_SFFN + (size_t)layer * DECB * 2 * DFF2, (LAS float*)(lds + LDS_BND), rss + (layer == 0 ? 0 : 2 * TP)};
            pg8::gemm_phase<pg8::EpiFFNUp<false>, true, true>(lds, g, S, E);
            pg8::StaticOrder S2; S2.init(69, 22, G, bx, true, true);
            pg8::EpiFFNUp<true> E2{E.act, E.cw, E.cb, E.st, E.outp, E.outs, E.bnd, E.rss};
            pg8::gemm_phase<pg8::EpiFFNUp<true>, true, true>(lds, g, S2, E2);
        }
        GRID_SYNC();
        {
            pg8::Gemm g{actb, Wdn_t + (size_t)layer * D * DFF, DFF, DFF, 0}; pg8::TailOrder S; S.init(69, 4, G, bx, false);
            pg8::EpiRes<false> E{nullptr, nullptr, nullptr, xb, layer == 0 ? rss + TP : nullptr};
            pg8::gemm_phase<pg8::EpiRes<false>, true, true, pg8::TailOrder>(lds, g, S, E);
        }
        GRID_SYNC();
        if (layer == 0) {
            {
                PHASE_IDS();
                const int gt = bx * NTHREADS + tid, NGT = G * NTHREADS;
                const float* rss1 = rss + TP; const float* nmw = norm_mix + D;
                for (int wi = gw; wi < (NPROMPT / 32) * 4; wi += NGW) {
                    const int cg = wi & 3, rr = (wi >> 2) * 2 + (lane >> 5), c = cg * 256 + (lane & 31) * 8;
                    const int sq = rr / (LP / 16), t0 = (rr - sq * (LP / 16)) * 16, r0 = sq * LP + t0;
                    if (cg == 0) pool_run<2, 16>(xb, rss1, nmw, pb, r0, t0, c); else if (cg == 1) pool_run<4, 16>(xb, rss1, nmw, pb, r0, t0, c);
                    else if (cg == 2) pool_run<8, 16>(xb, rss1, nmw, pb, r0, t0, c);
                    else { pool_run<16, 8>(xb, rss1, nmw, pb, r0, t0, c); pool_run<16, 8>(xb, rss1, nmw, pb, r0 + 8, t0 + 8, c); }
                }
                for (int wi = gw; wi < (NSAMP / 2) * 4; wi += NGW) {
                    const int cg = wi & 3, r = NPROMPT + (wi >> 2) * 2 + (lane >> 5), c = cg * 256 + (lane & 31) * 8;
                    if (cg == 0) pool_sample<2>(xb, rss1, nmw, st_pool, pb, r, c); else if (cg == 1) pool_sample<4>(xb, rss1, nmw, st_pool, pb, r, c);
                    else if (cg == 2) pool_sample<8>(xb, rss1, nmw, st_pool, pb, r, c); else pool_sample<16>(xb, rss1, nmw, st_pool, pb, r, c);
                }
                for (int i = gt; i < (BATCH + DECB) * 15 * (D / 8); i += NGT) { const int c = (i & 127) * 8, j = (i >> 7) % 15, seq = (i >> 7) / 15;
                    int r = -1;
                    if (seq < BATCH) r = seq * LP + LP - 15 + j; else if (j >= 7) r = NPROMPT + (seq - BATCH) * DECS + (j - 7);
                    f32x4 o0, o1;
                    if (r >= 0) { const u32x4 v = *(const u32x4*)(xb + (size_t)r * D + c); const float rs = rsqrtf(rss1[r] * (1.f / D) + EPS); const f32x4 wa = *(const f32x4*)(nmw + c), wb = *(const f32x4*)(nmw + c + 4);
                        o0 = (f32x4){__uint_as_float(v.x << 16), __uint_as_float(v.x & 0xffff0000u), __uint_as_float(v.y << 16), __uint_as_float(v.y & 0xffff0000u)} * rs * wa;
                        o1 = (f32x4){__uint_as_float(v.z << 16), __uint_as_float(v.z & 0xffff0000u), __uint_as_float(v.w << 16), __uint_as_float(v.w & 0xffff0000u)} * rs * wb; }
                    else { const float* sp = st_pool + ((size_t)(seq - BATCH) * 15 + 8 + j) * D + c; o0 = *(const f32x4*)sp; o1 = *(const f32x4*)(sp + 4); }
                    float* op = (seq < BATCH) ? out + O_PPOOL + ((size_t)seq * 15 + j) * D + c : out + O_SPOOL + ((size_t)(seq - BATCH) * 15 + j) * D + c;
                    *(f32x4*)op = o0; *(f32x4*)(op + 4) = o1; }
            }
            GRID_SYNC();
            {
                pg8::Gemm g{pb, Wp_t, D, 256, 256}; pg8::TailOrder S; S.init(69, 4, G, bx, false);
                pg8::EpiRes<false> E{nullptr, nullptr, nullptr, xb, rss + 2 * TP};
                pg8::gemm_phase<pg8::EpiRes<false>, true, true, pg8::TailOrder>(lds, g, S, E);
            }
            GRID_SYNC();
        }
    }

    { PHASE_IDS();
    auto ld_row = [&](int r, u32x4 (&w)[2]) { if (r < T) { const u32x4* xr = (const u32x4*)(xb + (size_t)r * D) + lane; w[0] = xr[0]; w[1] = xr[64]; } };
    u32x4 nw[2] = {(u32x4){0u, 0u, 0u, 0u}, (u32x4){0u, 0u, 0u, 0u}}; ld_row(gw, nw);
    for (int r = gw; r < T; r += NGW) {
        u32x4 cw2[2] = {nw[0], nw[1]};
        ld_row(r + NGW, nw);
        float* dst;
        if (r < NPROMPT) { const int b = r / LP, t = r - b * LP; if (t < NMETA) continue; dst = out + O_YP + ((size_t)b * SEQ + (t - NMETA)) * D; }
        else dst = out + O_YS + (size_t)(r - NPROMPT) * D;
        float f[2][8]; float s = 0.f;
#pragma unroll
        for (int j = 0; j < 2; ++j) { const unsigned ww[4] = {cw2[j].x, cw2[j].y, cw2[j].z, cw2[j].w};
#pragma unroll
            for (int e = 0; e < 4; ++e) { f[j][2 * e] = __uint_as_float(ww[e] << 16); f[j][2 * e + 1] = __uint_as_float(ww[e] & 0xffff0000u); s += f[j][2 * e] * f[j][2 * e] + f[j][2 * e + 1] * f[j][2 * e + 1]; } }
        const float rstd = rsqrtf(wave_sum(s) * (1.f / D) + EPS);
#pragma unroll
        for (int j = 0; j < 2; ++j) { const int c = 8 * lane + 512 * j; const f32x4 wa = *(const f32x4*)(norm_final + c), wb = *(const f32x4*)(norm_final + c + 4);
            *(f32x4*)(dst + c) = (f32x4){f[j][0], f[j][1], f[j][2], f[j][3]} * rstd * wa; *(f32x4*)(dst + c + 4) = (f32x4){f[j][4], f[j][5], f[j][6], f[j][7]} * rstd * wb; }
    }
    }
}

extern "C" void kernel_launch(void* const* d_in, const int* in_sizes, int n_in, void* d_out, int out_size, void* d_ws, size_t ws_size, hipStream_t stream) {
    static int grid_blocks = 0;
    if (grid_blocks == 0) {
        if (n_in != 22 || (size_t)out_size != O_END || ws_size < WS_END) { fprintf(stderr, "kernel_launch: unexpected shapes (n_in %d out %d ws %zu)\n", n_in, out_size, ws_size); grid_blocks = -1; return; }
        int dev = 0, cus = 0, per_cu = 0;
        hipGetDevice(&dev);
        hipDeviceGetAttribute(&cus, hipDeviceAttributeMultiprocessorCount, dev);
        if (hipFuncSetAttribute((const void*)fwd_megakernel, hipFuncAttributeMaxDynamicSharedMemorySize, LDS_BYTES) != hipSuccess) { fprintf(stderr, "kernel_launch: hipFuncSetAttribute failed\n"); grid_blocks = -1; return; }
        if (hipOccupancyMaxActiveBlocksPerMultiprocessor(&per_cu, (const void*)fwd_megakernel, NTHREADS, LDS_BYTES) != hipSuccess || per_cu < 1) { fprintf(stderr, "kernel_launch: occupancy query failed (%d)\n", per_cu); per_cu = 1; }
        (void)hipGetLastError();
        grid_blocks = cus * 1;
        if (grid_blocks < 128) { fprintf(stderr, "kernel_launch: needs at least 128 CUs\n"); grid_blocks = -1; return; }
        if (per_cu < 1) grid_blocks = -1;
    }
    if (grid_blocks < 0) return;
    if (hipMemsetAsync((char*)d_ws + WS_CTL, 0, 65536, stream) != hipSuccess) { fprintf(stderr, "kernel_launch: memset failed\n"); return; }
    Params p{};
    for (int i = 0; i < 22; ++i) p.in[i] = (const float*)d_in[i];
    p.out = (float*)d_out; p.ws = (unsigned char*)d_ws;
    void* args[] = {&p};
    hipError_t e = hipLaunchCooperativeKernel((const void*)fwd_megakernel, dim3(grid_blocks), dim3(NTHREADS), args, LDS_BYTES, stream);
    if (e != hipSuccess) fprintf(stderr, "cooperative launch failed: %s (grid %d)\n", hipGetErrorString(e), grid_blocks);
}
```

Measured before the change: 1.309 ms.

## Split-K tail of down-proj GEMM, early-start GDN scan, fold silu gating into epilogue

Down-projection tail tiles are now split along K into two halves. One half writes partial sums to workspace and bumps a flag, and the other spins on that flag before adding them in. GDN prep items that don't fill a whole wave of the grid are moved after the barrier, so scan blocks only wait on a counter when they reach the chunks that need them. silu(z)*norm_w is precomputed in the QKVZ GEMM epilogue instead of in the scan. The change also tweaks several other things: the WGM group size, nontemporal loads and stores, the prefetch width in the FFN conv, and rebalanced rmsnorm rows. The spin-waits add deadlock and correctness risk, with a poll bound that silently breaks out.

```diff
diff --git a/kernel.hip b/kernel.hip
--- a/kernel.hip
+++ b/kernel.hip
@@ -37,7 +37,7 @@
 
 constexpr size_t MiB = 1u << 20;
 constexpr size_t WS_CTL = 0, WS_GT = 128 * 1024, WS_RSS = 256 * 1024  , WS_WOUT = 1 * MiB, WS_BG = 3 * MiB, WS_QKV = 5 * MiB, WS_Z = 109 * MiB, WS_R1 = 144 * MiB, WS_HB0 = 144 * MiB, WS_WIN = 179 * MiB;
-constexpr size_t WS_X = 5 * MiB, WS_XB = 74 * MiB  , WS_ACT = 109 * MiB, WS_WUP = 220 * MiB, WS_WDN = 242 * MiB, WS_WP = 253 * MiB, WS_END = 256 * MiB;
+constexpr size_t WS_KSP = 5 * MiB  , WS_X = 5 * MiB, WS_XB = 74 * MiB  , WS_ACT = 109 * MiB, WS_WUP = 220 * MiB, WS_WDN = 242 * MiB, WS_WP = 253 * MiB, WS_END = 256 * MiB;
 constexpr int N_REC_WS = (int)((WS_END - WS_R1) / 73728);
 static_assert(WS_QKV + (size_t)TP * CONVCH * 2 <= WS_Z && WS_Z + (size_t)TP * D * 2 <= WS_R1 && WS_HB0 + (size_t)TP * D * 2 <= WS_WIN && WS_WIN + (size_t)4352 * D * 2 <= WS_END, "ws map 1");
 static_assert(WS_RSS + (size_t)3 * TP * 4 <= WS_WOUT && WS_X + (size_t)TP * D * 4 <= WS_XB && WS_XB + (size_t)TP * D * 2 <= WS_ACT && WS_ACT + (size_t)TP * DFF * 2 <= WS_WUP && WS_WUP + (size_t)2 * DFF2 * D * 2 <= WS_WDN && WS_WDN + (size_t)2 * D * DFF * 2 <= WS_WP && WS_WP + (size_t)D * 256 * 2 <= WS_END, "ws map 2");
@@ -69,7 +69,7 @@
 }
 
 namespace pg8 {
-constexpr int BM = 256, BK = 64, HALF = 128, HTB = HALF * BK * 2, STAGE_BYTES = 8 * HTB, NXCD = 8, WGM = 8;
+constexpr int BM = 256, BK = 64, HALF = 128, HTB = HALF * BK * 2, STAGE_BYTES = 8 * HTB, NXCD = 8, WGM = 4;
 __host__ __device__ __forceinline__ int lds_byte(int r, int c) { const int st = (r >> 4) * 2 + (c >> 5), rr = r & 15, cc = c & 31, ob = rr * 64 + cc * 2; return st * 1024 + (ob ^ (((ob >> 9) & 1) << 5)); }
 __host__ __device__ __forceinline__ void stage_rc(int b, int& R, int& C) { const int st = b / 1024, sb = b % 1024, swz = sb ^ (((sb >> 9) & 1) << 5); R = (st >> 1) * 16 + swz / 64; C = (st & 1) * 32 + (swz % 64) / 2; }
 __host__ __device__ __forceinline__ int perm32(int rho) { const int n = rho >> 4, i = rho & 15; return 8 * (i >> 2) + 4 * n + (i & 3); }
@@ -80,7 +80,7 @@
 __device__ __forceinline__ int tile_row0(int pm, bool ffn) { return ffn ? (pm < 65 ? 254 * pm : NPROMPT + 256 * (pm - 65)) : 256 * pm; }
 
 struct StaticOrder {
-    int nM, nN, nwg, G, c; bool ffn, samp;
+    int nM, nN, nwg, G, c; bool ffn, samp, ksplit = false;
     __device__ void init(int nM_, int nN_, int G_, int c_, bool ffn_, bool samp_ = false) { nM = ffn_ ? 65 : nM_; nN = nN_; nwg = nM * nN; G = G_; c = c_; ffn = ffn_; samp = samp_; }
     __device__ bool next(int i, Unit& u) const {
         u.q = 0;
@@ -102,8 +102,11 @@
             pm = fm + ((wgid % nig) % gsz); pn = (wgid % nig) / gsz;
         } else {
             const int idx = i == 0 ? (c - n1) : (G - n1) + (i - 1) * G + c;
-            ok = idx < 2 * (nM - rows1) * nN;
-            const int t = idx >> 1; pm = rows1 + t / nN; pn = t % nN; q = 1 + (idx & 1);
+            const int sh = ksplit ? 2 : 1;
+            ok = idx < ((nM - rows1) * nN << sh);
+            int t = idx >> sh, sub = idx & ((1 << sh) - 1);
+            if (ksplit) { const int nt2 = (nM - rows1) * nN * 2; if ((nt2 & 7) == 0 && idx < 2 * nt2) { const int hf = idx / nt2, r = idx - hf * nt2; t = r >> 1; sub = hf + 2 * (r & 1); } }
+            pm = rows1 + t / nN; pn = t % nN; q = 1 + sub;
         }
         u.pm = pm; u.pn = pn; u.q = q; return ok;
     }
@@ -147,8 +150,11 @@
 #pragma unroll
                 for (int n = 0; n < 2; ++n) acc[a][b][m][n] = (f32x4){0.f, 0.f, 0.f, 0.f};
     bf16x8 At[4][2], B0[2][2], B1[2][2];
-#define PG8_ROW0(u) (tile_row0((u).pm, S.ffn) + ((u).q == 2 ? HALF : 0))
-    const char* cA = (const char*)g.A + ((size_t)PG8_ROW0(cur) * lda + (size_t)cur.pn * acs) * 2; const char* cB = (const char*)g.Bt + (size_t)cur.pn * tstepB;
+#define PG8_ROW0(u) (tile_row0((u).pm, S.ffn) + (((u).q && (((u).q - 1) & 1)) ? HALF : 0))
+#define PG8_NT(u) ((S.ksplit && (u).q) ? (nt >> 1) : nt)
+#define PG8_KOFF(u) ((S.ksplit && (u).q > 2) ? (size_t)(nt >> 1) * kstep : (size_t)0)
+    const char* cA = (const char*)g.A + ((size_t)PG8_ROW0(cur) * lda + (size_t)cur.pn * acs) * 2 + PG8_KOFF(cur); const char* cB = (const char*)g.Bt + (size_t)cur.pn * tstepB + PG8_KOFF(cur);
+    int ntc = PG8_NT(cur);
     if constexpr (SP2) {
         PG8_STAGE(PG8_SB(0, 0), cB, voffB); PG8_STAGE(PG8_SB(0, 1), cB + hstepB, voffB); PG8_STAGE(PG8_SA(0, 0), cA, voffA); PG8_STAGE(PG8_SA(0, 1), cA + hstepA, voffA);
         if (wr == 1) PG8_BAR;
@@ -164,10 +170,10 @@
     }
     for (;;) {
         const bool has_next = S.next(ui + 1, nxt);
-        const char* nA = has_next ? (const char*)g.A + ((size_t)PG8_ROW0(nxt) * lda + (size_t)nxt.pn * acs) * 2 : cA; const char* nB = has_next ? (const char*)g.Bt + (size_t)nxt.pn * tstepB : cB;
+        const char* nA = has_next ? (const char*)g.A + ((size_t)PG8_ROW0(nxt) * lda + (size_t)nxt.pn * acs) * 2 + PG8_KOFF(nxt) : cA; const char* nB = has_next ? (const char*)g.Bt + (size_t)nxt.pn * tstepB + PG8_KOFF(nxt) : cB;
 #pragma unroll 1
-        for (int t = 0; t < nt; t += 2) {
-            const bool last = (t == nt - 2);
+        for (int t = 0; t < ntc; t += 2) {
+            const bool last = (t == ntc - 2);
             const char* a1 = cA + (size_t)(t + 1) * kstep;
             const char* a2 = last ? nA : cA + (size_t)(t + 2) * kstep; const char* b2 = last ? nB : cB + (size_t)(t + 2) * kstep;
             const char* a3 = a2 + kstep; const char* b3 = b2 + kstep;
@@ -211,13 +217,15 @@
                 for (int m = 0; m < 4; ++m)
 #pragma unroll
                     for (int n = 0; n < 2; ++n) acc[a][b][m][n] = (f32x4){0.f, 0.f, 0.f, 0.f};
-        cur = nxt; cA = nA; cB = nB; ++ui;
+        cur = nxt; cA = nA; cB = nB; ntc = PG8_NT(cur); ++ui;
         if constexpr (ALIGN_EPI) { if (wr == 1) PG8_BAR; }
     }
     PG8_WAIT_V(0);
     if constexpr (!ALIGN_EPI) { if (wr == 0) PG8_BAR; }
     PG8_BAR;
 #undef PG8_ROW0
+#undef PG8_NT
+#undef PG8_KOFF
 #undef PG8_SA
 #undef PG8_SB
 #undef PG8_STAGE
@@ -232,7 +240,7 @@
 
 struct EpiQKVZ {
     static constexpr bool PERM = true;
-    bf16_t* qkv; bf16_t* zb; float* bg; const float* A_log; const float* dt_bias;
+    bf16_t* qkv; bf16_t* zb; float* bg; const float* A_log; const float* dt_bias; const float* gnw;
     __device__ __forceinline__ void operator()(f32x4 (&acc)[2][2][4][2], const Unit& u, int row0t, int wr, int wc, int fr, int fq) const {
         if (u.pn == 16) {
             if (wc == 0 && fq < 2) {
@@ -258,6 +266,18 @@
         const int row0 = row0t + wr * 64 + fr; bf16_t* base; int ldc, colt;
         if (u.pn < 12) { base = qkv; ldc = CONVCH; colt = u.pn * BM; } else { base = zb; ldc = D; colt = (u.pn - 12) * BM; }
         const int col0 = colt + wc * 32 + 8 * fq;
+        if (u.pn >= 12) {
+            const f32x4 g0 = *(const f32x4*)(gnw + wc * 32 + 8 * fq), g1 = *(const f32x4*)(gnw + wc * 32 + 8 * fq + 4);
+#pragma unroll
+            for (int ai = 0; ai < 2; ++ai)
+#pragma unroll
+                for (int m = 0; m < 4; ++m)
+#pragma unroll
+                    for (int bj = 0; bj < 2; ++bj) { f32x4 v0 = acc[ai][bj][m][0], v1 = acc[ai][bj][m][1];
+#pragma unroll
+                        for (int e = 0; e < 4; ++e) { v0[e] = silu_f(v0[e]) * g0[e]; v1[e] = silu_f(v1[e]) * g1[e]; }
+                        acc[ai][bj][m][0] = v0; acc[ai][bj][m][1] = v1; }
+        }
 #pragma unroll
         for (int ai = 0; ai < 2; ++ai)
 #pragma unroll
@@ -265,13 +285,38 @@
 #pragma unroll
                 for (int bj = 0; bj < 2; ++bj) { const f32x4 v0 = acc[ai][bj][m][0], v1 = acc[ai][bj][m][1];
                     u32x4 w; w.x = cvt_pk_bf16(v0[0], v0[1]); w.y = cvt_pk_bf16(v0[2], v0[3]); w.z = cvt_pk_bf16(v1[0], v1[1]); w.w = cvt_pk_bf16(v1[2], v1[3]);
-                    *(u32x4*)(rowp + bj * HALF) = w; } }
+                    __builtin_nontemporal_store(w, (u32x4*)(rowp + bj * HALF)); } }
     }
 };
 template <bool FIRST> struct EpiRes {
     static constexpr bool PERM = true;
     const float* xp; const float* xs; const float* meta; bf16_t* xb; float* rss;
+    float* part = nullptr; unsigned* flag = nullptr; int prow1 = 0;
     __device__ __forceinline__ void operator()(f32x4 (&acc)[2][2][4][2], const Unit& u, int row0t, int wr, int wc, int fr, int fq) const {
+        if (part && u.q) {
+            const int sub = u.q - 1, pi = ((u.pm - prow1) * 4 + u.pn) * 2 + (sub & 1);
+            float* pp = part + (size_t)pi * (16 * 512 * 4) + ((wr * 4 + wc) * 64 + fq * 16 + fr) * 4;
+            if ((sub >> 1) == 0) {
+#pragma unroll
+                for (int m = 0; m < 4; ++m)
+#pragma unroll
+                    for (int bj = 0; bj < 2; ++bj)
+#pragma unroll
+                        for (int n = 0; n < 2; ++n) asm volatile("global_store_dwordx4 %0, %1, off sc0 sc1" :: "v"(pp + ((m * 2 + bj) * 2 + n) * 2048), "v"(acc[0][bj][m][n]) : "memory");
+                asm volatile("s_waitcnt vmcnt(0)" ::: "memory");
+                if (fr == 0 && fq == 0) __hip_atomic_fetch_add(flag + pi, 1u, __ATOMIC_RELAXED, __HIP_MEMORY_SCOPE_AGENT);
+                return;
+            }
+            { unsigned polls = 0;
+              while ((unsigned)__builtin_amdgcn_readfirstlane(__hip_atomic_load(flag + pi, __ATOMIC_RELAXED, __HIP_MEMORY_SCOPE_AGENT)) < 8u) { if (++polls > (1u << 20)) break; __builtin_amdgcn_s_sleep(4); }
+              __builtin_amdgcn_fence(__ATOMIC_ACQUIRE, "agent"); }
+#pragma unroll
+            for (int m = 0; m < 4; ++m)
+#pragma unroll
+                for (int bj = 0; bj < 2; ++bj)
+#pragma unroll
+                    for (int n = 0; n < 2; ++n) acc[0][bj][m][n] = acc[0][bj][m][n] + *(const f32x4*)(pp + ((m * 2 + bj) * 2 + n) * 2048);
+        }
         const int row0 = row0t + wr * 64 + fr, col0 = u.pn * BM + wc * 32 + 8 * fq;
 #pragma unroll
         for (int ai = 0; ai < 2; ++ai) { if (ai == 1 && u.q != 0) break;
@@ -280,7 +325,7 @@
                 const float* src = FIRST ? x0_row(xp, xs, meta, r) : nullptr; float ss = 0.f;
 #pragma unroll
                 for (int bj = 0; bj < 2; ++bj) { f32x4 b0 = (f32x4){0.f, 0.f, 0.f, 0.f}, b1 = b0;
-                    if (FIRST) { if (src) { b0 = *(const f32x4*)(src + col0 + bj * HALF); b1 = *(const f32x4*)(src + col0 + bj * HALF + 4); } }
+                    if (FIRST) { if (src) { b0 = __builtin_nontemporal_load((const f32x4*)(src + col0 + bj * HALF)); b1 = __builtin_nontemporal_load((const f32x4*)(src + col0 + bj * HALF + 4)); } }
                     else { const u32x4 w = *(const u32x4*)(rowp + bj * HALF);
                         b0 = (f32x4){__uint_as_float(w.x << 16), __uint_as_float(w.x & 0xffff0000u), __uint_as_float(w.y << 16), __uint_as_float(w.y & 0xffff0000u)};
                         b1 = (f32x4){__uint_as_float(w.z << 16), __uint_as_float(w.z & 0xffff0000u), __uint_as_float(w.w << 16), __uint_as_float(w.w & 0xffff0000u)}; }
@@ -426,12 +471,12 @@
 #pragma unroll
             for (int ai = 0; ai < 2; ++ai) {
 #pragma unroll
-                for (int mp = 0; mp < 4; mp += 2) {
-                    f32x4 pv[2];
-#pragma unroll
-                    for (int k = 0; k < 2; ++k) { pv[k] = (f32x4){0.f, 0.f, 0.f, 0.f}; if (t < 2) pv[k] = *(const f32x4*)((const char*)st + stoff + (unsigned)(((16 * ai + 2 * (mp + k)) * 2 * DFF2 + 4 * n) * 4)); }
-#pragma unroll
-                    for (int k = 0; k < 2; ++k) acc[ai][0][mp + k][n] = conv4s(acc[ai][0][mp + k][n], pv[k], t, w0, w1, w2, bsv);
+                for (int mp = 0; mp < 4; mp += 4) {
+                    f32x4 pv[4];
+#pragma unroll
+                    for (int k = 0; k < 4; ++k) { pv[k] = (f32x4){0.f, 0.f, 0.f, 0.f}; if (t < 2) pv[k] = *(const f32x4*)((const char*)st + stoff + (unsigned)(((16 * ai + 2 * (mp + k)) * 2 * DFF2 + 4 * n) * 4)); }
+#pragma unroll
+                    for (int k = 0; k < 4; ++k) acc[ai][0][mp + k][n] = conv4s(acc[ai][0][mp + k][n], pv[k], t, w0, w1, w2, bsv);
                     __builtin_amdgcn_sched_barrier(0);
                 }
             }
@@ -448,12 +493,12 @@
                 wk[0] = w0; wk[1] = w1; wk[2] = w2; wk[3] = bsv; }
             else { w0 = wk[0]; w1 = wk[1]; w2 = wk[2]; bsv = wk[3]; }
 #pragma unroll
-            for (int mp = 0; mp < 4; mp += 2) {
-            f32x4 pv[2];
-#pragma unroll
-            for (int k = 0; k < 2; ++k) { pv[k] = (f32x4){0.f, 0.f, 0.f, 0.f}; if (t < 2) pv[k] = *(const f32x4*)((const char*)st + stoff + (unsigned)(((16 * ai + 2 * (mp + k)) * 2 * DFF2 + DFF + 4 * n) * 4)); }
-#pragma unroll
-            for (int k = 0; k < 2; ++k) { const int m = mp + k;
+            for (int mp = 0; mp < 4; mp += 4) {
+            f32x4 pv[4];
+#pragma unroll
+            for (int k = 0; k < 4; ++k) { pv[k] = (f32x4){0.f, 0.f, 0.f, 0.f}; if (t < 2) pv[k] = *(const f32x4*)((const char*)st + stoff + (unsigned)(((16 * ai + 2 * (mp + k)) * 2 * DFF2 + DFF + 4 * n) * 4)); }
+#pragma unroll
+            for (int k = 0; k < 4; ++k) { const int m = mp + k;
                 const f32x4 uu = conv4s(acc[ai][1][m][n], pv[k], t, w0, w1, w2, bsv);
                 const f32x4 ua = acc[ai][0][m][n];
                 u32x2 w; w.x = cvt_pk_bf16(silu_f(ua[0]) * uu[0], silu_f(ua[1]) * uu[1]); w.y = cvt_pk_bf16(silu_f(ua[2]) * uu[2], silu_f(ua[3]) * uu[3]);
@@ -687,12 +732,12 @@
         const LAS float* nw = (const LAS float*)(lds + P3_NW) + 16 * seg; unsigned res[8];
 #pragma unroll
         for (int k2 = 0; k2 < 8; ++k2) { const float za = __uint_as_float(zz[k2] << 16), zc = __uint_as_float(zz[k2] & 0xffff0000u);
-            res[k2] = cvt_pk_bf16(of[2 * k2] * rstd * nw[2 * k2] * silu_f(za), of[2 * k2 + 1] * rstd * nw[2 * k2 + 1] * silu_f(zc)); }
+            res[k2] = cvt_pk_bf16(of[2 * k2] * rstd * za, of[2 * k2 + 1] * rstd * zc); }
         *(u32x4*)zr = (u32x4){res[0], res[1], res[2], res[3]}; *(u32x4*)(zr + 8) = (u32x4){res[4], res[5], res[6], res[7]};
     }
 }
 template <class RecFn>
-__device__ __forceinline__ void gdn_scan(LAS unsigned char* lds, int bh, int b0, RecFn rec_of, const float* gtarr, bf16_t* zb, const float* gnorm_w, float* Sout) {
+__device__ __forceinline__ void gdn_scan(LAS unsigned char* lds, int bh, int b0, RecFn rec_of, const float* gtarr, bf16_t* zb, const float* gnorm_w, float* Sout, const unsigned* late_cnt, unsigned late_need, int cwait) {
     const int tid = fresh_tid(), lane = tid & 63, wave = __builtin_amdgcn_readfirstlane(tid >> 6), g = lane >> 4, l15 = lane & 15;
     const int b = bh >> 3, h = bh & 7, bl = b - b0;
     const f32x4 z4 = (f32x4){0.f, 0.f, 0.f, 0.f};
@@ -703,6 +748,12 @@
     u32x2 Un[4]; float gtn; u32x4 zn0 = zu, zn1 = zu, zp0 = zu, zp1 = zu;
     const int zi = tid >> 3, zseg = tid & 7;
     if (tid < DV) ((LAS float*)(lds + P3_NW))[tid] = gnorm_w[tid];
+    auto late_wait = [&]() {
+        if (threadIdx.x == 0) { unsigned polls = 0;
+            while (__hip_atomic_load(late_cnt, __ATOMIC_RELAXED, __HIP_MEMORY_SCOPE_AGENT) < late_need) { if (++polls > (1u << 20)) break; __builtin_amdgcn_s_sleep(8); }
+            __builtin_amdgcn_fence(__ATOMIC_ACQUIRE, "agent"); asm volatile("s_waitcnt vmcnt(0)" ::: "memory"); }
+        __syncthreads(); };
+    if (cwait == 0) late_wait();
     {
         const unsigned char* rec = rec_of((bl * NCHUNK + 0) * 8 + h);
 #pragma unroll
@@ -716,6 +767,7 @@
     __syncthreads();
 #pragma unroll 1
     for (int c = 0; c < NCHUNK; ++c) {
+        if (c + 1 == cwait) late_wait();
         LAS unsigned char* buf = lds + P3_BUF + (c & 1) * REC_DMA;
         u32x2 Uc[4];
 #pragma unroll
@@ -811,7 +863,7 @@
     const int cq = tid >> 4, dki = tid & 15;
     const float* S0 = st_grec + ((size_t)sb * NH + h) * DK * DV;
 #pragma unroll
-    for (int rr = 0; rr < 8; ++rr) { const int dk = (tid >> 5) + 16 * rr, c4 = 4 * (tid & 31); *(LAS f32x4*)(Sst + dk * 132 + c4) = *(const f32x4*)(S0 + (size_t)dk * DV + c4); }
+    for (int rr = 0; rr < 8; ++rr) { const int dk = (tid >> 5) + 16 * rr, c4 = 4 * (tid & 31); *(LAS f32x4*)(Sst + dk * 132 + c4) = __builtin_nontemporal_load((const f32x4*)(S0 + (size_t)dk * DV + c4)); }
     for (int task = tid; task < 768; task += NTHREADS) { const int ch = task % 384, half = task / 384, part = ch >> 7, colq = part * 1024 + h * 128 + (ch & 127);
         LAS float* dst = (part == 0 ? qs : part == 1 ? ks : vs) + (ch & 127);
         const float w0 = gconv_w[colq], w1 = gconv_w[CONVCH + colq], w2 = gconv_w[2 * CONVCH + colq], w3 = gconv_w[3 * CONVCH + colq];
@@ -860,10 +912,10 @@
       const float rstd = rsqrtf(wave_sum(o0 * o0 + o1 * o1) * (1.f / DV) + EPS);
       bf16_t* zr = zb + (size_t)(rowbase + tt) * D + h * 128;
       const float z0 = bf2f(zr[lane]), z1 = bf2f(zr[64 + lane]);
-      zr[lane] = (bf16_t)(cvt_pk_bf16(o0 * rstd * gnorm_w[lane] * silu_f(z0), 0.f) & 0xffffu); zr[64 + lane] = (bf16_t)(cvt_pk_bf16(o1 * rstd * gnorm_w[64 + lane] * silu_f(z1), 0.f) & 0xffffu); }
+      zr[lane] = (bf16_t)(cvt_pk_bf16(o0 * rstd * z0, 0.f) & 0xffffu); zr[64 + lane] = (bf16_t)(cvt_pk_bf16(o1 * rstd * z1, 0.f) & 0xffffu); }
     float* So = srec + ((size_t)sb * NH + h) * DK * DV;
 #pragma unroll
-    for (int rr = 0; rr < 8; ++rr) { const int dk = (tid >> 5) + 16 * rr, c4 = 4 * (tid & 31); *(f32x4*)(So + (size_t)dk * DV + c4) = *(const LAS f32x4*)(Sst + dk * 132 + c4); }
+    for (int rr = 0; rr < 8; ++rr) { const int dk = (tid >> 5) + 16 * rr, c4 = 4 * (tid & 31); __builtin_nontemporal_store(*(const LAS f32x4*)(Sst + dk * 132 + c4), (f32x4*)(So + (size_t)dk * DV + c4)); }
     __syncthreads();
 }
 
@@ -932,7 +984,7 @@
 __device__ __forceinline__ void transpose_item(const float* W, int ldn, int K, bf16_t* WT, int dst_row0, const float* rowscale, LAS float* scr, int kb, int n0, int lane, const float* kscale = nullptr) {
     const int k0 = 64 * kb;
 #pragma unroll 8
-    for (int i = 0; i < 32; ++i) { const int kk = 2 * i + (lane >> 5); scr[kk * 33 + (lane & 31)] = W[(size_t)(k0 + kk) * ldn + n0 + (lane & 31)]; }
+    for (int i = 0; i < 32; ++i) { const int kk = 2 * i + (lane >> 5); scr[kk * 33 + (lane & 31)] = __builtin_nontemporal_load(W + (size_t)(k0 + kk) * ldn + n0 + (lane & 31)); }
     asm volatile("s_waitcnt lgkmcnt(0)" ::: "memory");
     const int c = lane & 7;
     float ks[8];
@@ -951,9 +1003,11 @@
 }
 __device__ __forceinline__ void gdn_all(LAS unsigned char* lds, const XcdBarrier& xbar, const int G, const int bx, unsigned char* ws, float* out, const bf16_t* qkv, const float* bg, const float* gconv_w,
                                         float* gtarr, bf16_t* zb, const float* gnorm_w, const float* st_gconv, const float* st_grec) {
+    const int nfull = NITEM_P / G, nlate = NITEM_P - nfull * G;
+    unsigned* late_cnt = (unsigned*)(ws + WS_CTL) + 8192 + 1024;
     {
-        { PrepRaw R; if (bx < NITEM_P) gdn_prep_load(R, bx, 0, qkv, bg, fresh_tid());
-          for (int item = bx; item < NITEM_P; item += G) gdn_prep_item(lds, item, 0, R, item + G < NITEM_P ? item + G : -1, qkv, bg, gconv_w, gdn_rec(ws, out, item), gtarr); }
+        { PrepRaw R; if (nfull > 0) gdn_prep_load(R, bx, 0, qkv, bg, fresh_tid());
+          for (int k = 0; k < nfull; ++k) { const int item = bx + k * G; gdn_prep_item(lds, item, 0, R, k + 1 < nfull ? item + G : -1, qkv, bg, gconv_w, gdn_rec(ws, out, item), gtarr); } }
         {
             const int tid = fresh_tid();
             const int gt = bx * NTHREADS + tid, NGT = G * NTHREADS;
@@ -963,9 +1017,16 @@
         }
     }
     xcd_barrier(xbar);
+    if (nlate > 0 && bx >= G - nlate) {
+        const int item = nfull * G + (bx - (G - nlate)); PrepRaw R; gdn_prep_load(R, item, 0, qkv, bg, fresh_tid());
+        gdn_prep_item(lds, item, 0, R, -1, qkv, bg, gconv_w, gdn_rec(ws, out, item), gtarr);
+        asm volatile("s_waitcnt vmcnt(0)" ::: "memory"); __syncthreads();
+        if (threadIdx.x == 0) { __builtin_amdgcn_fence(__ATOMIC_RELEASE, "agent"); asm volatile("s_waitcnt vmcnt(0)" ::: "memory"); __hip_atomic_fetch_add(late_cnt, 1u, __ATOMIC_RELAXED, __HIP_MEMORY_SCOPE_AGENT); }
+    }
     {
         auto rec_of = [=](int slot) -> const unsigned char* { return gdn_rec(ws, out, slot); };
-        if (bx < 64) gdn_scan(lds, bx, 0, rec_of, gtarr, zb, gnorm_w, out + O_PREC + (size_t)bx * DK * DV);
+        if (bx < 64) { const int cw = nfull * G / 8 - (bx >> 3) * NCHUNK;
+            gdn_scan(lds, bx, 0, rec_of, gtarr, zb, gnorm_w, out + O_PREC + (size_t)bx * DK * DV, late_cnt, (unsigned)nlate, nlate > 0 ? (cw < 0 ? 0 : cw) : NCHUNK + 1); }
         else for (int it = bx - 64; it < DECB * NH; it += G - 64) gdn_sample_item(lds, it, qkv, bg, gconv_w, st_gconv, st_grec, zb, gnorm_w, out + O_SREC);
     }
     xcd_barrier(xbar);
@@ -1084,20 +1145,22 @@
                 asm volatile("s_waitcnt lgkmcnt(0)" ::: "memory"); }
         }
         const f32x4* nw4 = (const f32x4*)norm_mix + lane;
+        const int n2 = (I_IN + I_OUT + I_X > NGW && I_IN + I_OUT + I_X < 2 * NGW) ? I_IN + I_OUT + I_X - NGW : 0, rs = NGW - n2, r0w = gw - n2;
+        if (r0w >= 0) {
         f32x4 nv[4], nv2[4];
-        { const float* xrow = x0_row(x_prompt, x_sample, meta, gw);
-#pragma unroll
-            for (int j = 0; j < 4; ++j) nv[j] = xrow ? ((const f32x4*)xrow + lane)[64 * j] : (f32x4){0.f, 0.f, 0.f, 0.f}; }
-        { const float* xrow = gw + NGW < TP ? x0_row(x_prompt, x_sample, meta, gw + NGW) : nullptr;
-#pragma unroll
-            for (int j = 0; j < 4; ++j) nv2[j] = xrow ? ((const f32x4*)xrow + lane)[64 * j] : (f32x4){0.f, 0.f, 0.f, 0.f}; }
-        for (int r = gw; r < TP; r += NGW) {
+        { const float* xrow = r0w < TP ? x0_row(x_prompt, x_sample, meta, r0w) : nullptr;
+#pragma unroll
+            for (int j = 0; j < 4; ++j) nv[j] = xrow ? __builtin_nontemporal_load((const f32x4*)xrow + lane + 64 * j) : (f32x4){0.f, 0.f, 0.f, 0.f}; }
+        { const float* xrow = r0w + rs < TP ? x0_row(x_prompt, x_sample, meta, r0w + rs) : nullptr;
+#pragma unroll
+            for (int j = 0; j < 4; ++j) nv2[j] = xrow ? __builtin_nontemporal_load((const f32x4*)xrow + lane + 64 * j) : (f32x4){0.f, 0.f, 0.f, 0.f}; }
+        for (int r = r0w; r < TP; r += rs) {
             f32x4 v[4];
 #pragma unroll
             for (int j = 0; j < 4; ++j) { v[j] = nv[j]; nv[j] = nv2[j]; }
-            if (r + 2 * NGW < TP) { const float* xrow = x0_row(x_prompt, x_sample, meta, r + 2 * NGW);
-#pragma unroll
-                for (int j = 0; j < 4; ++j) nv2[j] = xrow ? ((const f32x4*)xrow + lane)[64 * j] : (f32x4){0.f, 0.f, 0.f, 0.f}; }
+            if (r + 2 * rs < TP) { const float* xrow = x0_row(x_prompt, x_sample, meta, r + 2 * rs);
+#pragma unroll
+                for (int j = 0; j < 4; ++j) nv2[j] = xrow ? __builtin_nontemporal_load((const f32x4*)xrow + lane + 64 * j) : (f32x4){0.f, 0.f, 0.f, 0.f}; }
             float ssq = 0.f;
 #pragma unroll
             for (int j = 0; j < 4; ++j) ssq += (v[j].x * v[j].x + v[j].y * v[j].y) + (v[j].z * v[j].z + v[j].w * v[j].w);
@@ -1107,12 +1170,13 @@
             for (int j = 0; j < 4; ++j) { const f32x4 h = v[j] * rstd * nw4[64 * j];
                 o8[64 * j] = (unsigned long long)cvt_pk_bf16(h.x, h.y) | ((unsigned long long)cvt_pk_bf16(h.z, h.w) << 32); }
         }
+        }
     }
     GRID_SYNC();
 
     {
         pg8::Gemm g{hb0, Win_t, D, D, 0}; pg8::StaticOrder S; S.init(69, 17, G, bx, false);
-        pg8::EpiQKVZ E{qkv, zb, bg, A_log, dt_bias};
+        pg8::EpiQKVZ E{qkv, zb, bg, A_log, dt_bias, gnorm_w};
         for (int rep = 0; rep < REP_G1; ++rep) pg8::gemm_phase<pg8::EpiQKVZ, true, true>(lds, g, S, E);
     }
     GRID_SYNC();
@@ -1157,8 +1221,9 @@
         }
         GRID_SYNC();
         {
-            pg8::Gemm g{actb, Wdn_t + (size_t)layer * D * DFF, DFF, DFF, 0}; pg8::TailOrder S; S.init(69, 4, G, bx, false);
+            pg8::Gemm g{actb, Wdn_t + (size_t)layer * D * DFF, DFF, DFF, 0}; pg8::TailOrder S; S.init(69, 4, G, bx, false); S.ksplit = true;
             pg8::EpiRes<false> E{nullptr, nullptr, nullptr, xb, layer == 0 ? rss + TP : nullptr};
+            E.part = (float*)(ws + WS_KSP); E.flag = (unsigned*)(ws + WS_CTL) + 8192 + layer * 256; E.prow1 = (G / 4) < 69 ? (G / 4) : 69;
             pg8::gemm_phase<pg8::EpiRes<false>, true, true, pg8::TailOrder>(lds, g, S, E);
         }
         GRID_SYNC();
```

New measurement: 1.253 ms. 4.3% less time.
